# Kernel tuning notes

Hardware: AMD Instinct MI355X
Metric: run time of the kernel (lower is better)

## Reference

```python
"""Hybrid post-norm decoder layer stack (DeepNorm residual scaling).

Each layer is ONE mixer sub-layer with three parallel branches fed by the same
residual-stream input x (already LayerNorm-ed by the previous layer's post-norm):
  A) mLSTM matrix memory (xLSTM), chunkwise-parallel with running-max stabiliser
  B) short gated depthwise width-3 causal convolution (LFM2 / Hymba style)
  C) 4-head cross-attention into 256 fixed memory tokens
One combined input projection supplies every branch's q/k/v/gates, a SiLU gate
path per branch and three per-channel sigmoid merge gates. Each branch is
projected to D_MODEL, the branches are merged by their sigmoid gates and summed,
then one output projection; x <- LayerNorm(alpha * x + sublayer(x)).

Inputs:  x (BATCH, SEQ, D_MODEL), mem (BATCH, MEM_LEN, D_MODEL), per-layer params
         stacked on a leading DEPTH axis.
Output:  (BATCH, SEQ, D_MODEL)
"""
import jax, jax.numpy as jnp
from jax import lax
import numpy as np

D_MODEL = 4096
BATCH = 4
SEQ = 2048
DEPTH = 1

MEM_LEN = 256
M_HEADS = 8
M_QK_DIM = 256
M_V_DIM = 512
M_QK = M_HEADS * M_QK_DIM
M_V = M_HEADS * M_V_DIM
CHUNK = 64
F_BIAS_LO = 3.0
F_BIAS_HI = 6.0
CONV_WIDTH = 2048
CONV_K = 3
X_HEADS = 4
X_HEAD_DIM = 512
X_W = X_HEADS * X_HEAD_DIM
N_BRANCH = 3
SPLIT_SIZES = (M_QK, M_QK, M_V, M_V, M_V, M_HEADS, M_HEADS,
               CONV_WIDTH, CONV_WIDTH, CONV_WIDTH, CONV_WIDTH,
               X_W, X_W, N_BRANCH * D_MODEL)
VALUE_SLOTS = (2, 9)
F_SLOT = 6
D_IN = sum(SPLIT_SIZES)
DEEPNORM_ALPHA = (2 * DEPTH) ** 0.25
DEEPNORM_BETA = (8 * DEPTH) ** -0.25
LN_EPS = 1e-5


def _layernorm(x, w, b):
    xf = x.astype(jnp.float32)
    mu = xf.mean(-1, keepdims=True)
    var = jnp.mean(jnp.square(xf - mu), -1, keepdims=True)
    return ((xf - mu) * lax.rsqrt(var + LN_EPS)).astype(x.dtype) * w + b


def _mlstm_chunk(carry, inp):
    c_st, n_st, m_st = carry
    q, k, v, ig, lf = inp
    L = q.shape[2]
    b = jnp.cumsum(lf, axis=-1)
    g = b[..., -1]
    causal = jnp.tril(jnp.ones((L, L), dtype=bool))
    log_d = jnp.where(causal, b[..., :, None] - b[..., None, :] + ig[..., None, :], -jnp.inf)
    m_inter = b + m_st[..., None]
    m_t = jnp.maximum(log_d.max(-1), m_inter)
    s = jnp.einsum('bhtk,bhjk->bhtj', q, k) * jnp.exp(log_d - m_t[..., None])
    inter = jnp.exp(m_inter - m_t)
    num = jnp.einsum('bhtj,bhjv->bhtv', s, v) + inter[..., None] * jnp.einsum('bhtk,bhkv->bhtv', q, c_st)
    den = s.sum(-1) + inter * jnp.einsum('bhtk,bhk->bht', q, n_st)
    h = num / jnp.maximum(jnp.abs(den), jnp.exp(-m_t))[..., None]
    w = g[..., None] - b + ig
    m_new = jnp.maximum(g + m_st, w.max(-1))
    decay = jnp.exp(g + m_st - m_new)
    wk = jnp.exp(w - m_new[..., None])[..., None] * k
    c_new = decay[..., None, None] * c_st + jnp.einsum('bhjk,bhjv->bhkv', wk, v)
    n_new = decay[..., None] * n_st + wk.sum(2)
    return (c_new, n_new, m_new), h


def _mlstm(q, k, v, i_pre, f_pre):
    Bsz, S, H, dk = q.shape
    dv = v.shape[-1]
    nc = S // CHUNK
    f32 = jnp.float32

    def to_chunks(t):
        t = t.astype(f32).reshape((Bsz, nc, CHUNK, H) + t.shape[3:])
        return jnp.moveaxis(jnp.moveaxis(t, 1, 0), 3, 2)

    qc = to_chunks(q) * (dk ** -0.5)
    kc, vc = to_chunks(k), to_chunks(v)
    ic = to_chunks(i_pre)
    fc = jax.nn.log_sigmoid(to_chunks(f_pre))
    init = (jnp.zeros((Bsz, H, dk, dv), f32), jnp.zeros((Bsz, H, dk), f32), jnp.zeros((Bsz, H), f32))
    _, hs = lax.scan(_mlstm_chunk, init, (qc, kc, vc, ic, fc))
    hs = jnp.moveaxis(jnp.moveaxis(hs, 0, 1), 3, 2)
    return hs.reshape(Bsz, S, H, dv)


def _layer(x, mem, w_in, b_in, conv_w, mh_norm_w, w_mem_kv, w_proj_m, w_proj_c, w_proj_x, w_out, ln_w, ln_b):
    Bsz, S, _ = x.shape
    u = x @ w_in + b_in
    idx = [int(t) for t in np.cumsum(SPLIT_SIZES)[:-1]]
    mq, mk, mv, mo, mz, mi, mf, cb, cc, cx, cz, xq, xz, gates = jnp.split(u, idx, axis=-1)

    hm = _mlstm(mq.reshape(Bsz, S, M_HEADS, M_QK_DIM), mk.reshape(Bsz, S, M_HEADS, M_QK_DIM),
                mv.reshape(Bsz, S, M_HEADS, M_V_DIM), mi, mf)
    mu = hm.mean(-1, keepdims=True)
    var = jnp.mean(jnp.square(hm - mu), -1, keepdims=True)
    hm = (hm - mu) * lax.rsqrt(var + LN_EPS)
    hm = hm.reshape(Bsz, S, M_V).astype(x.dtype) * mh_norm_w
    y_m = hm * jax.nn.sigmoid(mo) * jax.nn.silu(mz)

    conv_out = lax.conv_general_dilated(cc * cx, conv_w[:, None, :], window_strides=(1,),
                                        padding=[(CONV_K - 1, 0)],
                                        dimension_numbers=('NWC', 'WIO', 'NWC'),
                                        feature_group_count=CONV_WIDTH)
    y_c = cb * conv_out * jax.nn.silu(cz)

    kv = mem @ w_mem_kv
    k_mem, v_mem = jnp.split(kv, 2, axis=-1)
    q = xq.reshape(Bsz, S, X_HEADS, X_HEAD_DIM)
    k_mem = k_mem.reshape(Bsz, -1, X_HEADS, X_HEAD_DIM)
    v_mem = v_mem.reshape(Bsz, -1, X_HEADS, X_HEAD_DIM)
    scores = jnp.einsum('bshd,bmhd->bhsm', q, k_mem).astype(jnp.float32) * (X_HEAD_DIM ** -0.5)
    p = jax.nn.softmax(scores, axis=-1).astype(x.dtype)
    attn = jnp.einsum('bhsm,bmhd->bshd', p, v_mem).reshape(Bsz, S, X_W)
    y_x = attn * jax.nn.silu(xz)

    g_m, g_c, g_x = jnp.split(jax.nn.sigmoid(gates), N_BRANCH, axis=-1)
    merged = g_m * (y_m @ w_proj_m) + g_c * (y_c @ w_proj_c) + g_x * (y_x @ w_proj_x)
    out = merged @ w_out
    return _layernorm(DEEPNORM_ALPHA * x + out, ln_w, ln_b)


def setup_inputs(seed: int = 0) -> dict:
    key = jax.random.key(seed)
    ks = jax.random.split(key, 14)
    nrm = jax.random.normal
    beta = DEEPNORM_BETA
    col_scale = jnp.concatenate([jnp.full((s,), beta if i in VALUE_SLOTS else 1.0, jnp.float32)
                                 for i, s in enumerate(SPLIT_SIZES)])
    w_in = nrm(ks[0], (DEPTH, D_MODEL, D_IN), jnp.float32) * (D_MODEL ** -0.5) * col_scale
    f_off = sum(SPLIT_SIZES[:F_SLOT])
    b_in = 0.01 * nrm(ks[1], (DEPTH, D_IN), jnp.float32)
    b_in = b_in.at[:, f_off:f_off + M_HEADS].add(jnp.linspace(F_BIAS_LO, F_BIAS_HI, M_HEADS))
    conv_w = nrm(ks[2], (DEPTH, CONV_K, CONV_WIDTH), jnp.float32) * (CONV_K ** -0.5)
    mh_norm_w = 1.0 + 0.02 * nrm(ks[3], (DEPTH, M_V), jnp.float32)
    kv_scale = jnp.concatenate([jnp.ones((X_W,), jnp.float32), jnp.full((X_W,), beta, jnp.float32)])
    w_mem_kv = nrm(ks[4], (DEPTH, D_MODEL, 2 * X_W), jnp.float32) * (D_MODEL ** -0.5) * kv_scale
    w_proj_m = nrm(ks[5], (DEPTH, M_V, D_MODEL), jnp.float32) * (M_V ** -0.5) * beta
    w_proj_c = nrm(ks[6], (DEPTH, CONV_WIDTH, D_MODEL), jnp.float32) * (CONV_WIDTH ** -0.5) * beta
    w_proj_x = nrm(ks[7], (DEPTH, X_W, D_MODEL), jnp.float32) * (X_W ** -0.5) * beta
    w_out = nrm(ks[8], (DEPTH, D_MODEL, D_MODEL), jnp.float32) * (D_MODEL ** -0.5) * beta
    ln_w = 1.0 + 0.02 * nrm(ks[9], (DEPTH, D_MODEL), jnp.float32)
    ln_b = 0.02 * nrm(ks[10], (DEPTH, D_MODEL), jnp.float32)
    x = nrm(ks[11], (BATCH, SEQ, D_MODEL), jnp.float32)
    mem = nrm(ks[12], (BATCH, MEM_LEN, D_MODEL), jnp.float32)
    return {"x": x, "mem": mem, "w_in": w_in, "b_in": b_in, "conv_w": conv_w,
            "mh_norm_w": mh_norm_w, "w_mem_kv": w_mem_kv, "w_proj_m": w_proj_m,
            "w_proj_c": w_proj_c, "w_proj_x": w_proj_x, "w_out": w_out,
            "ln_w": ln_w, "ln_b": ln_b}


def reference(x, mem, w_in, b_in, conv_w, mh_norm_w, w_mem_kv, w_proj_m, w_proj_c, w_proj_x, w_out, ln_w, ln_b):
    for l in range(DEPTH):
        x = _layer(x, mem, w_in[l], b_in[l], conv_w[l], mh_norm_w[l], w_mem_kv[l],
                   w_proj_m[l], w_proj_c[l], w_proj_x[l], w_out[l], ln_w[l], ln_b[l])
    return x
```

## Files before the change

### kernel.hip

```cpp
#include <hip/hip_runtime.h>
#include <cstdio>
#include <cstdint>

#define LAS __attribute__((address_space(3)))
#define GAS __attribute__((address_space(1)))
typedef unsigned short bf16_t;
typedef short bf16x8 __attribute__((ext_vector_type(8)));
typedef float f32x4 __attribute__((ext_vector_type(4)));
typedef float f32x2 __attribute__((ext_vector_type(2)));
typedef unsigned u32x4 __attribute__((ext_vector_type(4)));
typedef unsigned u32x2 __attribute__((ext_vector_type(2)));

constexpr int NB = 4, SEQ = 2048, T = NB * SEQ, D = 4096;
constexpr int DIN = 40976, NU = 41216;
constexpr int MEMLEN = 256, TM = NB * MEMLEN;
constexpr int UQ = 0, UK = 2048, UV = 4096, UO = 8192, UZ = 12288, UCB = 16384, UCC = 18432, UCX = 20480, UCZ = 22528,
              UXQ = 24576, UXZ = 26624, UG = 28672, UI = 40960, UF = 40968;
constexpr float LN_EPS = 1e-5f;
constexpr float DN_ALPHA = 1.189207115002721f;

constexpr size_t MiB = 1u << 20;
constexpr size_t WS_CTL = 0, CTL_ZERO_BYTES = 1 * MiB;
constexpr size_t WS_BU = 1 * MiB;
constexpr size_t WS_XB = 2 * MiB;
constexpr size_t WS_MEMB = 66 * MiB;
constexpr size_t WS_WINT = 74 * MiB;
constexpr size_t WS_WKVT = 396 * MiB;
constexpr size_t WS_WPMT = 428 * MiB;
constexpr size_t WS_WPCXT = 460 * MiB;
constexpr size_t WS_WOT = 492 * MiB;
constexpr size_t WS_U = 524 * MiB;
constexpr size_t WS_KMEM = 1168 * MiB;
constexpr size_t WS_VT = 1172 * MiB;
constexpr size_t WS_SC = 1176 * MiB;
constexpr size_t WS_PB = 1208 * MiB;
constexpr size_t WS_HRAW = 1224 * MiB;
constexpr size_t WS_YM = 1288 * MiB;
constexpr size_t WS_YCX = 1352 * MiB;
constexpr size_t WS_MERGED = 1416 * MiB;
constexpr size_t WS_END = 1480 * MiB;
constexpr int CW_BAR = 4096;

constexpr int RING_BYTES = 131072;
constexpr int LDSCTL_OFF = RING_BYTES, MISC_OFF = LDSCTL_OFF + 320;
constexpr int EPI_OFF = RING_BYTES + 1024, EPI_WAVE_BYTES = 16 * 144;
constexpr int LDS_BYTES = 163840;
static_assert(EPI_OFF + 8 * EPI_WAVE_BYTES <= LDS_BYTES, "LDS map");
constexpr int NWAVES = 8;

typedef __bf16 bf16x2_t __attribute__((ext_vector_type(2)));
__device__ __forceinline__ unsigned cvt_pk_bf16_asm(float lo, float hi) { unsigned r; asm("v_cvt_pk_bf16_f32 %0, %1, %2" : "=v"(r) : "v"(lo), "v"(hi)); return r; }
__device__ __forceinline__ unsigned cvt_pk_bf16(float lo, float hi) { const bf16x2_t v = __builtin_convertvector((f32x2){lo, hi}, bf16x2_t); return __builtin_bit_cast(unsigned, v); }
__device__ __forceinline__ float bf_lo(unsigned w) { return __uint_as_float(w << 16); }
__device__ __forceinline__ float bf_hi(unsigned w) { return __uint_as_float(w & 0xffff0000u); }
__device__ __forceinline__ float bf2f(bf16_t h) { return __uint_as_float(((unsigned)h) << 16); }
__device__ __forceinline__ float sigmoidf_(float x) { return __builtin_amdgcn_rcpf(1.0f + __expf(-x)); }
__device__ __forceinline__ float wave_sum(float v) {
#pragma unroll
    for (int o = 1; o < 64; o <<= 1) v += __shfl_xor(v, o);
    return v;
}
__device__ __forceinline__ float wave_max(float v) {
#pragma unroll
    for (int o = 1; o < 64; o <<= 1) v = fmaxf(v, __shfl_xor(v, o));
    return v;
}
#define LDS_WAIT() asm volatile("s_waitcnt lgkmcnt(0)" ::: "memory")
#define VM_WAIT() asm volatile("s_waitcnt vmcnt(0)" ::: "memory")

namespace pg8 {
constexpr int BM = 256, BK = 64, HALF = 128, HTB = HALF * BK * 2, STAGE_BYTES = 8 * HTB;
__host__ __device__ __forceinline__ int lds_byte(int r, int c) { const int st = (r >> 4) * 2 + (c >> 5), rr = r & 15, cc = c & 31, ob = rr * 64 + cc * 2; return st * 1024 + (ob ^ (((ob >> 9) & 1) << 5)); }
__host__ __device__ __forceinline__ void stage_rc(int b, int& R, int& C) { const int st = b / 1024, sb = b % 1024, swz = sb ^ (((sb >> 9) & 1) << 5); R = (st >> 1) * 16 + swz / 64; C = (st & 1) * 32 + (swz % 64) / 2; }
__host__ __device__ __forceinline__ int perm32(int rho) { const int n = rho >> 4, i = rho & 15; return 8 * (i >> 2) + 4 * n + (i & 3); }

struct Unit { const char* A; const char* B; int nt, pm, pn, kind; };

__device__ __forceinline__ bool tile_map(long L, int nM, int nN, int& pm, int& pn) {
    const int nwg = nM * nN; if (L >= nwg) return false;
    int wgid = (int)L; { const int q = nwg / 8, r = nwg % 8, xcd = wgid % 8, off = wgid / 8; wgid = (xcd < r ? xcd * (q + 1) : r * (q + 1) + (xcd - r) * q) + off; }
    const int nig = 8 * nN, gid = wgid / nig, fm = gid * 8, gsz = (nM - fm) < 8 ? (nM - fm) : 8;
    pm = fm + ((wgid % nig) % gsz); pn = (wgid % nig) / gsz; return true;
}

template <class Epi, class Sched, bool ALIGN_EPI, bool SP2, bool APACK, bool BPACK>
__device__ __forceinline__ void gemm_phase(LAS unsigned char* lds, const int lda, const int ldb, const Sched& S, const Epi& E) {
    const int tid = threadIdx.x, wid = __builtin_amdgcn_readfirstlane(tid >> 6), lane = tid & 63, wr = wid >> 2, wc = wid & 3, fr = lane & 15, fq = lane >> 4;
    unsigned voffA[2], voffB[2];
#pragma unroll
    for (int i = 0; i < 2; ++i) { int R, C; stage_rc(tid * 16 + i * 8192, R, C); const int Rb = Epi::PERM ? ((R & ~31) + perm32(R & 31)) : R;
        voffA[i] = APACK ? (unsigned)(tid * 16 + i * 8192) : (unsigned)(R * lda + C * 2); voffB[i] = BPACK ? (unsigned)(tid * 16 + i * 8192) : (unsigned)(Rb * ldb + C * 2); }
    const size_t kstepA = APACK ? (size_t)16384 : (size_t)(BK * 2), kstepB = BPACK ? (size_t)16384 : (size_t)(BK * 2);
    const size_t hstepA = APACK ? (size_t)lda : (size_t)HALF * lda, hstepB = BPACK ? (size_t)ldb : (size_t)HALF * ldb;
    const unsigned ldsw = (unsigned)wid * 1024u;
    const int aoff = lds_byte(wr * 64 + fr, fq * 8), boff = lds_byte(wc * 32 + fr, fq * 8);
#define PG8_SA(b, h) (((b) * 2 + (h)) * HTB)
#define PG8_SB(b, h) ((4 + (b) * 2 + (h)) * HTB)
#define PG8_STAGE(bufoff, gbase, voff) do { _Pragma("unroll") for (int _i = 0; _i < 2; ++_i) \
        __builtin_amdgcn_global_load_lds((const unsigned*)((const char*)(gbase) + (voff)[_i]), (LAS unsigned*)(lds + (bufoff) + ldsw + _i * 8192), 16, 0, 0); } while (0)
#define PG8_LDA(dst, b, h) do { _Pragma("unroll") for (int m = 0; m < 4; ++m) _Pragma("unroll") for (int k = 0; k < 2; ++k) dst[m][k] = *(const LAS bf16x8*)(lds + PG8_SA(b, h) + aoff + m * 2048 + k * 1024); } while (0)
#define PG8_LDB(dst, b, h) do { _Pragma("unroll") for (int n = 0; n < 2; ++n) _Pragma("unroll") for (int k = 0; k < 2; ++k) dst[n][k] = *(const LAS bf16x8*)(lds + PG8_SB(b, h) + boff + n * 2048 + k * 1024); } while (0)
#define PG8_MMA(ai, bj, At, Bt) do { __builtin_amdgcn_s_setprio(1); _Pragma("unroll") for (int m = 0; m < 4; ++m) _Pragma("unroll") for (int n = 0; n < 2; ++n) _Pragma("unroll") for (int k = 0; k < 2; ++k) \
        acc[ai][bj][m][n] = __builtin_amdgcn_mfma_f32_16x16x32_bf16(Bt[n][k], At[m][k], acc[ai][bj][m][n], 0, 0, 0); __builtin_amdgcn_s_setprio(0); } while (0)
#define PG8_WAIT_V(n) asm volatile("s_waitcnt vmcnt(" #n ")" ::: "memory")
#define PG8_WAIT_L(n) asm volatile("s_waitcnt lgkmcnt(" #n ")" ::: "memory")
#define PG8_BAR __builtin_amdgcn_s_barrier()
#define PG8_SCHED __builtin_amdgcn_sched_barrier(0)
    Unit cur, nxt; int ui = 0;
    if (!S.next(0, cur)) return;
    f32x4 acc[2][2][4][2];
#pragma unroll
    for (int a = 0; a < 2; ++a)
#pragma unroll
        for (int b = 0; b < 2; ++b)
#pragma unroll
            for (int m = 0; m < 4; ++m)
#pragma unroll
                for (int n = 0; n < 2; ++n) acc[a][b][m][n] = (f32x4){0.f, 0.f, 0.f, 0.f};
    bf16x8 At[4][2], B0[2][2], B1[2][2];
    const char* cA = cur.A; const char* cB = cur.B;
    if constexpr (SP2) {
        PG8_STAGE(PG8_SB(0, 0), cB, voffB); PG8_STAGE(PG8_SB(0, 1), cB + hstepB, voffB); PG8_STAGE(PG8_SA(0, 0), cA, voffA); PG8_STAGE(PG8_SA(0, 1), cA + hstepA, voffA);
        if (wr == 1) PG8_BAR;
        PG8_WAIT_V(2); PG8_BAR;
        PG8_STAGE(PG8_SB(1, 0), cB + kstepB, voffB); PG8_STAGE(PG8_SA(1, 0), cA + kstepA, voffA); PG8_STAGE(PG8_SB(1, 1), cB + hstepB + kstepB, voffB);
        PG8_WAIT_V(6); PG8_BAR;
    } else {
        PG8_STAGE(PG8_SB(0, 0), cB, voffB); PG8_STAGE(PG8_SA(0, 0), cA, voffA); PG8_STAGE(PG8_SB(0, 1), cB + hstepB, voffB); PG8_STAGE(PG8_SA(0, 1), cA + hstepA, voffA);
        if (wr == 1) PG8_BAR;
        PG8_WAIT_V(4); PG8_BAR;
        PG8_STAGE(PG8_SB(1, 0), cB + kstepB, voffB); PG8_STAGE(PG8_SA(1, 0), cA + kstepA, voffA); PG8_STAGE(PG8_SB(1, 1), cB + hstepB + kstepB, voffB);
        PG8_WAIT_V(6); PG8_BAR;
    }
    for (;;) {
        const bool has_next = S.next(ui + 1, nxt);
        const char* nA = has_next ? nxt.A : cA; const char* nB = has_next ? nxt.B : cB;
        const int nt = cur.nt;
#pragma clang loop unroll(disable)
        for (int t = 0; t < nt; t += 2) {
            const bool last = (t == nt - 2);
            const char* a1 = cA + (size_t)(t + 1) * kstepA;
            const char* a2 = last ? nA : cA + (size_t)(t + 2) * kstepA; const char* b2 = last ? nB : cB + (size_t)(t + 2) * kstepB;
            const char* a3 = a2 + kstepA; const char* b3 = b2 + kstepB;
            if constexpr (SP2) {
            PG8_LDB(B0, 0, 0); PG8_LDB(B1, 0, 1); PG8_SCHED; PG8_LDA(At, 0, 0); PG8_STAGE(PG8_SA(1, 1), a1 + hstepA, voffA);
            PG8_WAIT_V(8); PG8_WAIT_L(0); PG8_BAR; PG8_MMA(0, 0, At, B0); PG8_MMA(0, 1, At, B1); PG8_BAR; PG8_SCHED;
            PG8_LDA(At, 0, 1); PG8_STAGE(PG8_SB(0, 0), b2, voffB); PG8_STAGE(PG8_SB(0, 1), b2 + hstepB, voffB); PG8_STAGE(PG8_SA(0, 0), a2, voffA);
            PG8_WAIT_V(8); PG8_WAIT_L(0); PG8_BAR; PG8_MMA(1, 0, At, B0); PG8_MMA(1, 1, At, B1); PG8_BAR; PG8_SCHED;
            PG8_LDB(B0, 1, 0); PG8_LDB(B1, 1, 1); PG8_SCHED; PG8_LDA(At, 1, 0); PG8_STAGE(PG8_SA(0, 1), a2 + hstepA, voffA);
            PG8_WAIT_V(8); PG8_WAIT_L(0); PG8_BAR; PG8_MMA(0, 0, At, B0); PG8_MMA(0, 1, At, B1); PG8_BAR; PG8_SCHED;
            PG8_LDA(At, 1, 1); PG8_STAGE(PG8_SB(1, 0), b3, voffB); PG8_STAGE(PG8_SB(1, 1), b3 + hstepB, voffB); PG8_STAGE(PG8_SA(1, 0), a3, voffA);
            PG8_WAIT_V(8); PG8_WAIT_L(0); PG8_BAR; PG8_MMA(1, 0, At, B0); PG8_MMA(1, 1, At, B1); PG8_BAR; PG8_SCHED;
            } else {
            PG8_LDB(B0, 0, 0); PG8_SCHED; PG8_LDA(At, 0, 0); PG8_STAGE(PG8_SA(1, 1), a1 + hstepA, voffA);
            PG8_WAIT_L(8); PG8_BAR; PG8_WAIT_L(0); PG8_MMA(0, 0, At, B0); PG8_BAR; PG8_SCHED;
            PG8_LDB(B1, 0, 1); PG8_STAGE(PG8_SB(0, 0), b2, voffB);
            PG8_BAR; PG8_WAIT_L(0); PG8_MMA(0, 1, At, B1); PG8_BAR;
            PG8_LDA(At, 0, 1); PG8_STAGE(PG8_SA(0, 0), a2, voffA);
            PG8_BAR; PG8_WAIT_L(0); PG8_MMA(1, 0, At, B0); PG8_BAR; PG8_SCHED;
            PG8_STAGE(PG8_SB(0, 1), b2 + hstepB, voffB);
            PG8_WAIT_V(6); PG8_BAR; PG8_MMA(1, 1, At, B1); PG8_BAR;
            PG8_LDB(B0, 1, 0); PG8_SCHED; PG8_LDA(At, 1, 0); PG8_STAGE(PG8_SA(0, 1), a2 + hstepA, voffA);
            PG8_WAIT_L(8); PG8_BAR; PG8_WAIT_L(0); PG8_MMA(0, 0, At, B0); PG8_BAR; PG8_SCHED;
            PG8_LDB(B1, 1, 1); PG8_STAGE(PG8_SB(1, 0), b3, voffB);
            PG8_BAR; PG8_WAIT_L(0); PG8_MMA(0, 1, At, B1); PG8_BAR;
            PG8_LDA(At, 1, 1); PG8_STAGE(PG8_SA(1, 0), a3, voffA);
            PG8_BAR; PG8_WAIT_L(0); PG8_MMA(1, 0, At, B0); PG8_BAR; PG8_SCHED;
            PG8_STAGE(PG8_SB(1, 1), b3 + hstepB, voffB);
            PG8_WAIT_V(6); PG8_BAR; PG8_MMA(1, 1, At, B1); PG8_BAR;
            }
        }
        if constexpr (ALIGN_EPI) { if (wr == 0) PG8_BAR; }
        E(acc, cur, wr, wc, fr, fq);
        if (!has_next) break;
        if (!(Epi::KEEP && cur.kind != 2)) {
#pragma unroll
        for (int a = 0; a < 2; ++a)
#pragma unroll
            for (int b = 0; b < 2; ++b)
#pragma unroll
                for (int m = 0; m < 4; ++m)
#pragma unroll
                    for (int n = 0; n < 2; ++n) acc[a][b][m][n] = (f32x4){0.f, 0.f, 0.f, 0.f};
        }
        cur = nxt; cA = nA; cB = nB; ++ui;
        if constexpr (ALIGN_EPI) { if (wr == 1) PG8_BAR; }
    }
    PG8_WAIT_V(0);
    if constexpr (!ALIGN_EPI) { if (wr == 0) PG8_BAR; }
    PG8_BAR;
#undef PG8_SA
#undef PG8_SB
#undef PG8_STAGE
#undef PG8_LDA
#undef PG8_LDB
#undef PG8_MMA
#undef PG8_WAIT_V
#undef PG8_WAIT_L
#undef PG8_BAR
#undef PG8_SCHED
}
}
using pg8::Unit;
constexpr size_t PKB = 16384;
__device__ __forceinline__ size_t pk_off(int row, int col, int ktiles) { return ((size_t)(row >> 7) * ktiles + (col >> 6)) * PKB + pg8::lds_byte(row & 127, col & 63); }

#define XB_TMO      128
#define XB_XCNT(j)  (256  + 64 * (j))
#define XB_XSUB(j)  (1280 + 64 * (j))
#define XB_XGEN(j)  (2304 + 64 * (j))
#define XB_TOP      3328
#define XB_TOPGEN   3392
#define XCD_BAR_WORDS 3456
#define XB_SPIN_CAP (1u << 18)

__device__ __forceinline__ unsigned xb_ld(unsigned* p)              { return __hip_atomic_load(p, __ATOMIC_RELAXED, __HIP_MEMORY_SCOPE_AGENT); }
__device__ __forceinline__ unsigned xb_add(unsigned* p, unsigned v) { return __hip_atomic_fetch_add(p, v, __ATOMIC_RELAXED, __HIP_MEMORY_SCOPE_AGENT); }
__device__ __forceinline__ unsigned xb_xcc_id() { return (unsigned)__builtin_amdgcn_s_getreg((3 << 11) | 20) & 0xFu; }
#define XB_SPIN(cond, bar) do { unsigned _sp = 0; while (cond) { __builtin_amdgcn_s_sleep(1); \
    if ((++_sp & 255u) == 0u) { if (xb_ld(&(bar)[XB_TMO])) break; if (_sp > XB_SPIN_CAP) { atomicAdd(&(bar)[XB_TMO], 1u); break; } } } } while (0)

struct XcdBarrier { unsigned* bar; unsigned x; volatile LAS unsigned* st; };

__device__ __forceinline__ XcdBarrier xcd_barrier_post(unsigned* bar, volatile LAS unsigned* st) {
    XcdBarrier b; b.bar = bar; b.x = xb_xcc_id(); b.st = st;
    if (threadIdx.x == 0) (void)xb_add(&bar[XB_XCNT(b.x)], 1u);
    return b;
}
__device__ __forceinline__ void xcd_barrier_complete(unsigned* bar, unsigned x, unsigned& nloc, unsigned& nx) {
    const unsigned G = gridDim.x * gridDim.y * gridDim.z;
    unsigned sum, cnt, mine, sp = 0u;
    for (;;) {
        sum = 0u; cnt = 0u; mine = 0u;
#pragma unroll
        for (unsigned j = 0; j < 16; ++j) { const unsigned c = xb_ld(&bar[XB_XCNT(j)]); sum += c; cnt += (c > 0u) ? 1u : 0u; mine = (j == x) ? c : mine; }
        if (sum == G) break;
        __builtin_amdgcn_s_sleep(1);
        if ((++sp & 255u) == 0u) { if (xb_ld(&bar[XB_TMO])) break; if (sp > XB_SPIN_CAP) { atomicAdd(&bar[XB_TMO], 1u); break; } }
    }
    nloc = mine > 0u ? mine : 1u; nx = cnt > 0u ? cnt : 1u;
}
__device__ __forceinline__ void xcd_barrier(const XcdBarrier& b) {
    asm volatile("s_waitcnt vmcnt(0)" ::: "memory");
    __syncthreads();
    if (threadIdx.x == 0) {
        unsigned* bar = b.bar;
        __builtin_amdgcn_s_waitcnt(0);
        unsigned nloc = b.st[0], nx = b.st[1];
        if (nloc == 0u) { xcd_barrier_complete(bar, b.x, nloc, nx); b.st[0] = nloc; b.st[1] = nx; }
        const unsigned old = xb_add(&bar[XB_XSUB(b.x)], 1u);
        const unsigned gen = old / nloc;
        if (old + 1u == (gen + 1u) * nloc) {
            __builtin_amdgcn_fence(__ATOMIC_RELEASE, "agent");
            asm volatile("s_waitcnt vmcnt(0)" ::: "memory");
            const unsigned og = xb_add(&bar[XB_TOP], 1u);
            const unsigned tg = og / nx;
            if (og + 1u == (tg + 1u) * nx) xb_add(&bar[XB_TOPGEN], 1u);
            else XB_SPIN(xb_ld(&bar[XB_TOPGEN]) == tg, bar);
            __builtin_amdgcn_fence(__ATOMIC_ACQUIRE, "agent");
            xb_add(&bar[XB_XGEN(b.x)], 1u);
            asm volatile("s_waitcnt vmcnt(0)" ::: "memory");
        } else {
            XB_SPIN(xb_ld(&bar[XB_XGEN(b.x)]) == gen, bar);
            __builtin_amdgcn_fence(__ATOMIC_ACQUIRE, "agent");
            asm volatile("s_waitcnt vmcnt(0)" ::: "memory");
        }
    }
    __syncthreads();
}

struct Params {
    const float *x, *mem, *w_in, *b_in, *conv_w, *mh_norm_w, *w_mem_kv, *w_proj_m, *w_proj_c, *w_proj_x, *w_out, *ln_w, *ln_b;
    float* out; unsigned char* ws;
    int ph_lo, ph_hi;
};

__device__ __forceinline__ void transpose_item_pk(const float* src, size_t src_ld, int col0, int ncv, unsigned char* img, int ktiles, int n0, int k0, LAS unsigned* scr, int lane, int kdst_off = 0) {
    const float* sp = src + (size_t)k0 * src_ld + col0 + lane;
    if (ncv > 0) {
        float a[32], b[32];
#pragma unroll
        for (int i = 0; i < 32; ++i) { a[i] = 0.f; b[i] = 0.f; if (lane < ncv) { a[i] = __builtin_nontemporal_load(sp + (size_t)(2 * i) * src_ld); b[i] = __builtin_nontemporal_load(sp + (size_t)(2 * i + 1) * src_ld); } }
#pragma unroll
        for (int i = 0; i < 32; ++i) scr[i * 66 + lane] = cvt_pk_bf16_asm(a[i], b[i]);
    } else {
#pragma unroll 8
        for (int i = 0; i < 32; ++i) scr[i * 66 + lane] = 0u;
    }
    LDS_WAIT(); asm volatile("" ::: "memory");
    const int rr = lane >> 2, ch = lane & 3;
    unsigned char* blk = img + ((size_t)(2 * (n0 >> 8)) * ktiles + ((k0 + kdst_off) >> 6)) * PKB;
    const int wcs = (n0 >> 6) & 3;
#pragma unroll
    for (int sub = 0; sub < 8; ++sub) {
        const int grp = sub >> 2, np = (sub >> 1) & 1, k32 = sub & 1;
        const int nl = 32 * grp + 8 * (rr >> 2) + 4 * np + (rr & 3);
        const LAS unsigned* s = scr + (16 * k32 + 4 * ch) * 66 + nl;
        u32x4 o; o.x = s[0]; o.y = s[66]; o.z = s[132]; o.w = s[198];
        const int rho = 32 * wcs + 16 * np + rr;
        *(u32x4*)(blk + (size_t)grp * ktiles * PKB + pg8::lds_byte(rho, 32 * k32 + 8 * ch)) = o;
    }
    LDS_WAIT(); asm volatile("" ::: "memory");
}
__device__ __forceinline__ void cvt_item_pk(const float* src, unsigned char* img, int item, int lane) {
    const int rg = item >> 5, cg4 = item & 31, rr = lane >> 2, ch = lane & 3, row = rg * 16 + rr;
    f32x4 a[4], b[4];
#pragma unroll
    for (int q = 0; q < 4; ++q) { const int col = (cg4 * 4 + q) * 32 + 8 * ch;
        a[q] = __builtin_nontemporal_load((const f32x4*)(src + (size_t)row * 4096 + col)); b[q] = __builtin_nontemporal_load((const f32x4*)(src + (size_t)row * 4096 + col + 4)); }
#pragma unroll
    for (int q = 0; q < 4; ++q) { const int col = (cg4 * 4 + q) * 32 + 8 * ch;
        u32x4 o; o.x = cvt_pk_bf16_asm(a[q][0], a[q][1]); o.y = cvt_pk_bf16_asm(a[q][2], a[q][3]); o.z = cvt_pk_bf16_asm(b[q][0], b[q][1]); o.w = cvt_pk_bf16_asm(b[q][2], b[q][3]);
        *(u32x4*)(img + pk_off(row, col, 64)) = o; }
}
__device__ __forceinline__ void p0_prologue(const Params& p, LAS unsigned char* lds, int gw, int NGW, int wave, int lane) {
    LAS unsigned* scr = (LAS unsigned*)(lds + wave * 8448);
    unsigned char* ws = p.ws;
    constexpr int I_IN = 64 * 644, I_KV = 64 * 64, I_PM = 64 * 64, I_PC = 32 * 64, I_PX = 32 * 64, I_O = 64 * 64;
    constexpr int NITEMS = I_IN + I_KV + I_PM + I_PC + I_PX + I_O;
    for (int it = gw; it < NITEMS; it += NGW) {
        int r = it;
        if (r < I_IN) { const int kb = r / 644, nb = r % 644, n0 = nb * 64; int col0, ncv;
            if (n0 < 16384) { col0 = n0; ncv = 64; } else if (n0 < 40960) { col0 = n0 + 16; ncv = 64; } else if (n0 == 40960) { col0 = 16384; ncv = 16; } else { col0 = 0; ncv = 0; }
            transpose_item_pk(p.w_in, DIN, col0, ncv, ws + WS_WINT, 64, n0, kb * 64, scr, lane); continue; }
        r -= I_IN;
        if (r < I_KV) { transpose_item_pk(p.w_mem_kv, 4096, (r % 64) * 64, 64, ws + WS_WKVT, 64, (r % 64) * 64, (r / 64) * 64, scr, lane); continue; }
        r -= I_KV;
        if (r < I_PM) { transpose_item_pk(p.w_proj_m, 4096, (r % 64) * 64, 64, ws + WS_WPMT, 64, (r % 64) * 64, (r / 64) * 64, scr, lane); continue; }
        r -= I_PM;
        if (r < I_PC) { transpose_item_pk(p.w_proj_c, 4096, (r % 64) * 64, 64, ws + WS_WPCXT, 64, (r % 64) * 64, (r / 64) * 64, scr, lane); continue; }
        r -= I_PC;
        if (r < I_PX) { transpose_item_pk(p.w_proj_x, 4096, (r % 64) * 64, 64, ws + WS_WPCXT, 64, (r % 64) * 64, (r / 64) * 64, scr, lane, 2048); continue; }
        r -= I_PX;
        transpose_item_pk(p.w_out, 4096, (r % 64) * 64, 64, ws + WS_WOT, 64, (r % 64) * 64, (r / 64) * 64, scr, lane);
    }
    for (int it = gw; it < (T / 16) * 32; it += NGW) cvt_item_pk(p.x, ws + WS_XB, it, lane);
    for (int it = gw; it < (TM / 16) * 32; it += NGW) cvt_item_pk(p.mem, ws + WS_MEMB, it, lane);
    float* BU = (float*)(ws + WS_BU);
    for (int c = gw * 64 + lane; c < NU; c += NGW * 64) {
        float v = 0.f;
        if (c < 16384) v = p.b_in[c]; else if (c < 40960) v = p.b_in[c + 16]; else if (c < 40976) v = p.b_in[16384 + (c - 40960)];
        BU[c] = v;
    }
}

__device__ __forceinline__ int act_of(int c0) {
    if (c0 >= UO && c0 < UZ) return 1;
    if (c0 >= UZ && c0 < UCB) return 2;
    if (c0 >= UCZ && c0 < UXQ) return 2;
    if (c0 >= UXZ && c0 < UG) return 2;
    if (c0 >= UG && c0 < UI) return 1;
    return 0;
}
struct SchedP1 {
    int G, c; const char *xb, *memb, *wint, *wkvt;
    __device__ __forceinline__ bool next(int i, Unit& u) const {
        long L = (long)i * G + c;
        if (L < 5152) { pg8::tile_map(L, 32, 161, u.pm, u.pn); u.A = xb + (size_t)u.pm * (128 * PKB); u.B = wint + (size_t)u.pn * (128 * PKB); u.nt = 64; u.kind = 0; return true; }
        L -= 5152;
        if (L < 64) { u.pm = (int)L / 16; u.pn = (int)L % 16; u.A = memb + (size_t)u.pm * (128 * PKB); u.B = wkvt + (size_t)u.pn * (128 * PKB); u.nt = 64; u.kind = 1; return true; }
        return false;
    }
};
struct EpiP1 {
    static constexpr bool PERM = true, KEEP = false;
    bf16_t* U; const float* bU; bf16_t* KMEM; bf16_t* VT; LAS unsigned char* lds;
    __device__ __forceinline__ void operator()(f32x4 (&acc)[2][2][4][2], const Unit& u, int wr, int wc, int fr, int fq) const {
        asm volatile("" : "+v"(fr), "+v"(fq));
#if defined(MK_PROBE_EPI_OFF)
        if (u.kind != 77) return;
#endif
        const int row0 = wr * 64 + fr, col0 = wc * 64 + 8 * fq;
        if (u.kind == 1 && u.pn >= 8) {
            bf16_t* vb = VT + (size_t)((u.pn - 8) * 256 + col0) * 1024 + u.pm * 256 + row0;
#pragma unroll
            for (int ai = 0; ai < 2; ++ai)
#pragma unroll
                for (int m = 0; m < 4; ++m)
#pragma unroll
                    for (int bj = 0; bj < 2; ++bj)
#pragma unroll
                        for (int n = 0; n < 2; ++n)
#pragma unroll
                            for (int j = 0; j < 4; j += 2) { const unsigned w = cvt_pk_bf16(acc[ai][bj][m][n][j], acc[ai][bj][m][n][j + 1]);
                                bf16_t* q = vb + (size_t)(bj * 32 + 4 * n + j) * 1024 + ai * 128 + m * 16;
                                q[0] = (bf16_t)(w & 0xffffu); q[1024] = (bf16_t)(w >> 16); }
            return;
        }
        bf16_t* base; int ldc; const float* bias; int act = 0; float sc = 1.f;
        if (u.kind == 0) { const int c0 = u.pn * 256; base = U + (size_t)u.pm * 256 * NU + c0; ldc = NU; bias = bU + c0; act = act_of(c0); if (c0 < UK) sc = 0.0625f; }
        else { base = KMEM + (size_t)u.pm * 256 * 2048 + u.pn * 256; ldc = 2048; bias = nullptr; }
        f32x4 bv[2][2];
#pragma unroll
        for (int bj = 0; bj < 2; ++bj)
#pragma unroll
            for (int n = 0; n < 2; ++n) bv[bj][n] = bias ? *(const f32x4*)(bias + col0 + bj * 32 + 4 * n) : (f32x4){0.f, 0.f, 0.f, 0.f};
        const int wid = wr * 4 + wc, lane = fr + 16 * fq;
        LAS unsigned char* stg = lds + EPI_OFF + wid * EPI_WAVE_BYTES;
        LAS unsigned char* wp = stg + fr * 144 + fq * 16;
        const LAS unsigned char* rp = stg + (lane >> 3) * 144 + (lane & 7) * 16;
        bf16_t* gp = base + (size_t)(wr * 64 + (lane >> 3)) * ldc + wc * 64 + (lane & 7) * 8;
#pragma unroll
        for (int ai = 0; ai < 2; ++ai)
#pragma unroll
            for (int m = 0; m < 4; ++m) {
#pragma unroll
                for (int bj = 0; bj < 2; ++bj) { f32x4 v0 = acc[ai][bj][m][0] + bv[bj][0], v1 = acc[ai][bj][m][1] + bv[bj][1];
                    if (act) {
#pragma unroll
                        for (int j = 0; j < 4; ++j) { const float s0 = sigmoidf_(v0[j]), s1 = sigmoidf_(v1[j]); v0[j] = (act == 1) ? s0 : v0[j] * s0; v1[j] = (act == 1) ? s1 : v1[j] * s1; } }
                    v0 = v0 * sc; v1 = v1 * sc;
                    u32x4 w; w.x = cvt_pk_bf16(v0[0], v0[1]); w.y = cvt_pk_bf16(v0[2], v0[3]); w.z = cvt_pk_bf16(v1[0], v1[1]); w.w = cvt_pk_bf16(v1[2], v1[3]);
                    *(LAS u32x4*)(wp + bj * 64) = w; }
                asm volatile("" ::: "memory");
                const u32x4 o0 = *(const LAS u32x4*)rp, o1 = *(const LAS u32x4*)(rp + 8 * 144);
                asm volatile("" ::: "memory");
                bf16_t* g0 = gp + (size_t)(ai * 128 + m * 16) * ldc;
                __builtin_nontemporal_store(o0, (u32x4*)g0); __builtin_nontemporal_store(o1, (u32x4*)(g0 + (size_t)8 * ldc)); }
    }
};
struct SchedQK {
    int G, c; const char *u, *kmem;
    __device__ __forceinline__ bool next(int i, Unit& un) const {
        const int L = i * G + c; if (L >= 128) return false;
        const int head = L & 3, rt = L >> 2;
        un.pm = rt; un.pn = head; un.A = u + ((size_t)rt * 256 * NU + UXQ + head * 512) * 2; un.B = kmem + ((size_t)(rt >> 3) * 256 * 2048 + head * 512) * 2; un.nt = 8; un.kind = 0; return true;
    }
};
struct EpiSC {
    static constexpr bool PERM = false, KEEP = false;
    float* SC;
    __device__ __forceinline__ void operator()(f32x4 (&acc)[2][2][4][2], const Unit& u, int wr, int wc, int fr, int fq) const {
        asm volatile("" : "+v"(fr), "+v"(fq));
        const float sc = 0.04419417382415922f;
        float* base = SC + (size_t)u.pm * 256 * 1024 + u.pn * 256;
        const int row0 = wr * 64 + fr, col0 = wc * 32 + 4 * fq;
#pragma unroll
        for (int ai = 0; ai < 2; ++ai)
#pragma unroll
            for (int m = 0; m < 4; ++m) { float* rowp = base + (size_t)(row0 + ai * 128 + m * 16) * 1024 + col0;
#pragma unroll
                for (int bj = 0; bj < 2; ++bj)
#pragma unroll
                    for (int n = 0; n < 2; ++n) *(f32x4*)(rowp + bj * 128 + n * 16) = acc[ai][bj][m][n] * sc; }
    }
};
struct SchedPV {
    int G, c; const char *pb, *vt;
    __device__ __forceinline__ bool next(int i, Unit& un) const {
        const int L = i * G + c; if (L >= 256) return false;
        const int n2 = L & 1, head = (L >> 1) & 3, rt = L >> 3;
        un.pm = rt; un.pn = head * 2 + n2; un.A = pb + ((size_t)rt * 256 * 1024 + head * 256) * 2; un.B = vt + ((size_t)(head * 512 + n2 * 256) * 1024 + (rt >> 3) * 256) * 2; un.nt = 4; un.kind = 0; return true;
    }
};
struct EpiPV {
    static constexpr bool PERM = true, KEEP = false;
    const bf16_t* U; bf16_t* YCX;
    __device__ __forceinline__ void operator()(f32x4 (&acc)[2][2][4][2], const Unit& u, int wr, int wc, int fr, int fq) const {
        asm volatile("" : "+v"(fr), "+v"(fq));
        const bf16_t* zb = U + (size_t)u.pm * 256 * NU + UXZ + u.pn * 256;
        const int row0 = wr * 64 + fr, col0 = wc * 32 + 8 * fq;
        const unsigned lane_off = (unsigned)((fr * 64 + fq * 16) ^ (((fr >> 3) & 1) << 5));
        unsigned char* ob = (unsigned char*)YCX + (size_t)(32 + 4 * u.pn + (wc >> 1)) * PKB + (wc & 1) * 1024 + lane_off;
#pragma unroll
        for (int ai = 0; ai < 2; ++ai)
#pragma unroll
            for (int m = 0; m < 4; ++m) { const size_t r = (size_t)(row0 + ai * 128 + m * 16);
#pragma unroll
                for (int bj = 0; bj < 2; ++bj) { const u32x4 z = *(const u32x4*)(zb + r * NU + col0 + bj * 128);
                    const f32x4 v0 = acc[ai][bj][m][0], v1 = acc[ai][bj][m][1];
                    u32x4 w; w.x = cvt_pk_bf16(v0[0] * bf_lo(z.x), v0[1] * bf_hi(z.x)); w.y = cvt_pk_bf16(v0[2] * bf_lo(z.y), v0[3] * bf_hi(z.y));
                    w.z = cvt_pk_bf16(v1[0] * bf_lo(z.z), v1[1] * bf_hi(z.z)); w.w = cvt_pk_bf16(v1[2] * bf_lo(z.w), v1[3] * bf_hi(z.w));
                    *(u32x4*)(ob + ((size_t)(2 * u.pm + ai) * 64 + 2 * bj) * PKB + (size_t)((4 * wr + m) * 2) * 1024) = w; }
                asm volatile("" ::: "memory"); }
    }
};
struct SchedMerge {
    int G, c; const char *ym, *ycx, *wpmt, *wpcxt;
    __device__ __forceinline__ bool next(int i, Unit& u) const {
        const int r = i / 3, br = i - 3 * r;
        if (!pg8::tile_map((long)r * G + c, 32, 16, u.pm, u.pn)) return false;
        u.kind = br;
        if (br == 0) { u.A = ym + (size_t)u.pm * (128 * PKB); u.B = wpmt + (size_t)u.pn * (128 * PKB); u.nt = 64; }
        else { u.A = ycx + (size_t)u.pm * (128 * PKB) + (br == 2 ? 32 * PKB : 0); u.B = wpcxt + (size_t)u.pn * (128 * PKB) + (br == 2 ? 32 * PKB : 0); u.nt = 32; }
        return true;
    }
};
struct EpiMerge {
    static constexpr bool PERM = true, KEEP = true;
    const bf16_t* U; unsigned char* MERGED;
    __device__ __forceinline__ void operator()(f32x4 (&acc)[2][2][4][2], const Unit& u, int wr, int wc, int fr, int fq) const {
        asm volatile("" : "+v"(fr), "+v"(fq));
        const int br = u.kind;
        const bf16_t* gb = U + (size_t)u.pm * 256 * NU + UG + br * 4096 + u.pn * 256;
        const int row0 = wr * 64 + fr, col0 = wc * 64 + 8 * fq;
        unsigned char* mb = MERGED + (size_t)(4 * u.pn + wc) * PKB + (unsigned)((fr * 64 + fq * 16) ^ (((fr >> 3) & 1) << 5));
        const float tiny = 1e-30f;
#pragma unroll
        for (int ai = 0; ai < 2; ++ai)
#pragma unroll
            for (int m = 0; m < 4; ++m) { const size_t r = (size_t)(row0 + ai * 128 + m * 16);
#pragma unroll
                for (int bj = 0; bj < 2; ++bj) { const int cc = col0 + bj * 32;
                    const u32x4 g = *(const u32x4*)(gb + r * NU + cc);
                    float f[8] = {bf_lo(g.x), bf_hi(g.x), bf_lo(g.y), bf_hi(g.y), bf_lo(g.z), bf_hi(g.z), bf_lo(g.w), bf_hi(g.w)};
                    if (br != 0) {
#pragma unroll
                        for (int j = 0; j < 8; ++j) f[j] = fmaxf(f[j], tiny); }
                    if (br != 2) { const u32x4 g2 = *(const u32x4*)(gb + r * NU + cc + 4096);
                        const float d[8] = {bf_lo(g2.x), bf_hi(g2.x), bf_lo(g2.y), bf_hi(g2.y), bf_lo(g2.z), bf_hi(g2.z), bf_lo(g2.w), bf_hi(g2.w)};
#pragma unroll
                        for (int j = 0; j < 8; ++j) f[j] = f[j] * __builtin_amdgcn_rcpf(fmaxf(d[j], tiny)); }
                    f32x4 v0 = acc[ai][bj][m][0], v1 = acc[ai][bj][m][1];
                    v0[0] *= f[0]; v0[1] *= f[1]; v0[2] *= f[2]; v0[3] *= f[3]; v1[0] *= f[4]; v1[1] *= f[5]; v1[2] *= f[6]; v1[3] *= f[7];
                    if (br != 2) { acc[ai][bj][m][0] = v0; acc[ai][bj][m][1] = v1; }
                    else { u32x4 w; w.x = cvt_pk_bf16(v0[0], v0[1]); w.y = cvt_pk_bf16(v0[2], v0[3]); w.z = cvt_pk_bf16(v1[0], v1[1]); w.w = cvt_pk_bf16(v1[2], v1[3]);
                        *(u32x4*)(mb + ((size_t)(2 * u.pm + ai) * 64) * PKB + (size_t)((4 * wr + m) * 2 + bj) * 1024) = w; } }
                asm volatile("" ::: "memory"); }
    }
};
struct SchedOut {
    int G, c; const char *merged, *wot;
    __device__ __forceinline__ bool next(int i, Unit& u) const {
        if (!pg8::tile_map((long)i * G + c, 32, 16, u.pm, u.pn)) return false;
        u.A = merged + (size_t)u.pm * (128 * PKB); u.B = wot + (size_t)u.pn * (128 * PKB); u.nt = 64; u.kind = 0; return true;
    }
};
struct EpiOut {
    static constexpr bool PERM = true, KEEP = false;
    const float* x; float* out;
    __device__ __forceinline__ void operator()(f32x4 (&acc)[2][2][4][2], const Unit& u, int wr, int wc, int fr, int fq) const {
        asm volatile("" : "+v"(fr), "+v"(fq));
        const size_t ob = (size_t)u.pm * 256 * 4096 + u.pn * 256;
        const int row0 = wr * 64 + fr, col0 = wc * 64 + 8 * fq;
#pragma unroll
        for (int ai = 0; ai < 2; ++ai)
#pragma unroll
            for (int m = 0; m < 4; ++m) { const size_t r = (size_t)(row0 + ai * 128 + m * 16);
#pragma unroll
                for (int bj = 0; bj < 2; ++bj)
#pragma unroll
                    for (int n = 0; n < 2; ++n) { const size_t o = ob + r * 4096 + col0 + bj * 32 + n * 4;
                        const f32x4 xv = *(const f32x4*)(x + o);
                        *(f32x4*)(out + o) = xv * DN_ALPHA + acc[ai][bj][m][n]; }
                asm volatile("" ::: "memory"); }
    }
};

__device__ __forceinline__ void conv_phase(const Params& p, int gtid, int NGT) {
    const bf16_t* U = (const bf16_t*)(p.ws + WS_U); bf16_t* YCX = (bf16_t*)(p.ws + WS_YCX);
    for (int idx = gtid; idx < T * 256; idx += NGT) {
        const int t = idx >> 8, c = (idx & 255) * 8, tl = t & (SEQ - 1);
        const bf16_t* row = U + (size_t)t * NU;
        const u32x4 cb = *(const u32x4*)(row + UCB + c), cz = *(const u32x4*)(row + UCZ + c);
        const unsigned cbw[4] = {cb.x, cb.y, cb.z, cb.w}, czw[4] = {cz.x, cz.y, cz.z, cz.w};
        float accv[8];
#pragma unroll
        for (int j = 0; j < 8; ++j) accv[j] = 0.f;
#pragma unroll
        for (int w = 0; w < 3; ++w) {
            const int dt = 2 - w;
            if (tl >= dt) {
                const bf16_t* r2 = row - (size_t)dt * NU;
                const u32x4 a = *(const u32x4*)(r2 + UCC + c), b = *(const u32x4*)(r2 + UCX + c);
                const unsigned aw[4] = {a.x, a.y, a.z, a.w}, bw[4] = {b.x, b.y, b.z, b.w};
                const f32x4 w0 = *(const f32x4*)(p.conv_w + w * 2048 + c), w1 = *(const f32x4*)(p.conv_w + w * 2048 + c + 4);
                const float wv[8] = {w0[0], w0[1], w0[2], w0[3], w1[0], w1[1], w1[2], w1[3]};
#pragma unroll
                for (int j = 0; j < 4; ++j) { accv[2 * j] += wv[2 * j] * (bf_lo(aw[j]) * bf_lo(bw[j])); accv[2 * j + 1] += wv[2 * j + 1] * (bf_hi(aw[j]) * bf_hi(bw[j])); }
            }
        }
        u32x4 o; unsigned ow[4];
#pragma unroll
        for (int j = 0; j < 4; ++j) ow[j] = cvt_pk_bf16(bf_lo(cbw[j]) * accv[2 * j] * bf_lo(czw[j]), bf_hi(cbw[j]) * accv[2 * j + 1] * bf_hi(czw[j]));
        o.x = ow[0]; o.y = ow[1]; o.z = ow[2]; o.w = ow[3];
        *(u32x4*)((unsigned char*)YCX + pk_off(t, c, 64)) = o;
    }
}
__device__ __forceinline__ void softmax_phase(const Params& p, int gw, int NGW, int lane) {
    const float* SC = (const float*)(p.ws + WS_SC); bf16_t* PB = (bf16_t*)(p.ws + WS_PB);
    for (int it = gw; it < T * 4; it += NGW) {
        const f32x4 s = *(const f32x4*)(SC + (size_t)it * 256 + 4 * lane);
        const float mx = wave_max(fmaxf(fmaxf(s[0], s[1]), fmaxf(s[2], s[3])));
        const float e0 = __expf(s[0] - mx), e1 = __expf(s[1] - mx), e2 = __expf(s[2] - mx), e3 = __expf(s[3] - mx);
        const float inv = 1.0f / wave_sum((e0 + e1) + (e2 + e3));
        u32x2 o; o.x = cvt_pk_bf16(e0 * inv, e1 * inv); o.y = cvt_pk_bf16(e2 * inv, e3 * inv);
        *(u32x2*)(PB + (size_t)it * 256 + 4 * lane) = o;
    }
}
__device__ __forceinline__ void ym_phase(const Params& p, int gw, int NGW, int lane) {
    const bf16_t* U = (const bf16_t*)(p.ws + WS_U); const bf16_t* HR = (const bf16_t*)(p.ws + WS_HRAW); bf16_t* YM = (bf16_t*)(p.ws + WS_YM);
    for (int it = gw; it < T * 8; it += NGW) {
        const int t = it >> 3, h = it & 7, c = h * 512 + 8 * lane;
        const u32x4 hv = *(const u32x4*)(HR + (size_t)t * 4096 + c);
        const u32x4 mo = *(const u32x4*)(U + (size_t)t * NU + UO + c), mz = *(const u32x4*)(U + (size_t)t * NU + UZ + c);
        const f32x4 w0 = *(const f32x4*)(p.mh_norm_w + c), w1 = *(const f32x4*)(p.mh_norm_w + c + 4);
        float v[8] = {bf_lo(hv.x), bf_hi(hv.x), bf_lo(hv.y), bf_hi(hv.y), bf_lo(hv.z), bf_hi(hv.z), bf_lo(hv.w), bf_hi(hv.w)};
        float s = 0.f;
#pragma unroll
        for (int j = 0; j < 8; ++j) s += v[j];
        const float mean = wave_sum(s) * (1.0f / 512.0f);
        float q = 0.f;
#pragma unroll
        for (int j = 0; j < 8; ++j) { v[j] -= mean; q += v[j] * v[j]; }
        const float rstd = 1.0f / sqrtf(wave_sum(q) * (1.0f / 512.0f) + LN_EPS);
        const float g[8] = {bf_lo(mo.x) * bf_lo(mz.x), bf_hi(mo.x) * bf_hi(mz.x), bf_lo(mo.y) * bf_lo(mz.y), bf_hi(mo.y) * bf_hi(mz.y),
                            bf_lo(mo.z) * bf_lo(mz.z), bf_hi(mo.z) * bf_hi(mz.z), bf_lo(mo.w) * bf_lo(mz.w), bf_hi(mo.w) * bf_hi(mz.w)};
        const float wv[8] = {w0[0], w0[1], w0[2], w0[3], w1[0], w1[1], w1[2], w1[3]};
        u32x4 o; unsigned ow[4];
#pragma unroll
        for (int j = 0; j < 4; ++j) ow[j] = cvt_pk_bf16(v[2 * j] * rstd * wv[2 * j] * g[2 * j], v[2 * j + 1] * rstd * wv[2 * j + 1] * g[2 * j + 1]);
        o.x = ow[0]; o.y = ow[1]; o.z = ow[2]; o.w = ow[3];
        *(u32x4*)((unsigned char*)YM + pk_off(t, c, 64)) = o;
    }
}
__device__ __forceinline__ void ln_phase(const Params& p, int gw, int NGW, int lane) {
    for (int m = gw; m < T; m += NGW) {
        f32x4* r = (f32x4*)(p.out + (size_t)m * D) + lane;
        f32x4 v[16]; float s = 0.f;
#pragma unroll
        for (int j = 0; j < 16; ++j) { v[j] = r[64 * j]; s += (v[j][0] + v[j][1]) + (v[j][2] + v[j][3]); }
        const float mean = wave_sum(s) * (1.0f / D); float q = 0.f;
#pragma unroll
        for (int j = 0; j < 16; ++j) { v[j] = v[j] - mean; q += (v[j][0] * v[j][0] + v[j][1] * v[j][1]) + (v[j][2] * v[j][2] + v[j][3] * v[j][3]); }
        const float rstd = 1.0f / sqrtf(wave_sum(q) * (1.0f / D) + LN_EPS);
#pragma unroll
        for (int j = 0; j < 16; ++j) { const f32x4 w = *((const f32x4*)p.ln_w + lane + 64 * j), b = *((const f32x4*)p.ln_b + lane + 64 * j); r[64 * j] = v[j] * rstd * w + b; }
    }
}

__device__ __forceinline__ void mlstm_naive(const Params& p, LAS unsigned char* lds, int unit, int wave, int lane) {
    const int s = unit & 7, h = (unit >> 3) & 7, b = unit >> 6;
    LAS float* part = (LAS float*)lds;
    LAS float* pden = part + 2 * 8 * 64;
    const bf16_t* Ub = (const bf16_t*)(p.ws + WS_U) + (size_t)(b * SEQ) * NU;
    bf16_t* HR = (bf16_t*)(p.ws + WS_HRAW) + (size_t)(b * SEQ) * 4096 + h * 512 + s * 64 + lane;
    float C[32], n[32];
#pragma unroll
    for (int d = 0; d < 32; ++d) { C[d] = 0.f; n[d] = 0.f; }
    float m = 0.f;
    for (int t = 0; t < SEQ; ++t) {
        const bf16_t* row = Ub + (size_t)t * NU;
        u32x4 kk[4], qq[4];
#pragma unroll
        for (int j = 0; j < 4; ++j) { kk[j] = *(const u32x4*)(row + UK + h * 256 + wave * 32 + 8 * j); qq[j] = *(const u32x4*)(row + UQ + h * 256 + wave * 32 + 8 * j); }
        const float vv = bf2f(row[UV + h * 512 + s * 64 + lane]);
        const float ig = bf2f(row[UI + h]), fp = bf2f(row[UF + h]);
        const float lf = fminf(fp, 0.f) - log1pf(__expf(-fabsf(fp)));
        const float mn = fmaxf(lf + m, ig), fd = __expf(lf + m - mn), iw = __expf(ig - mn);
        m = mn;
        float num = 0.f, den = 0.f;
#pragma unroll
        for (int j = 0; j < 4; ++j) {
            const unsigned kw[4] = {kk[j].x, kk[j].y, kk[j].z, kk[j].w}, qw[4] = {qq[j].x, qq[j].y, qq[j].z, qq[j].w};
#pragma unroll
            for (int e = 0; e < 4; ++e) {
                const int d = 8 * j + 2 * e;
                const float k0 = iw * bf_lo(kw[e]), k1 = iw * bf_hi(kw[e]), q0 = bf_lo(qw[e]), q1 = bf_hi(qw[e]);
                C[d] = fd * C[d] + k0 * vv; n[d] = fd * n[d] + k0; num += q0 * C[d]; den += q0 * n[d];
                C[d + 1] = fd * C[d + 1] + k1 * vv; n[d + 1] = fd * n[d + 1] + k1; num += q1 * C[d + 1]; den += q1 * n[d + 1];
            }
        }
        const int buf = t & 1;
        part[(buf * 8 + wave) * 64 + lane] = num; if (lane == 0) pden[buf * 8 + wave] = den;
        __syncthreads();
        if (wave == (t & 7)) {
            float nt_ = 0.f, dt_ = 0.f;
#pragma unroll
            for (int w = 0; w < 8; ++w) { nt_ += part[(buf * 8 + w) * 64 + lane]; dt_ += pden[buf * 8 + w]; }
            const float hv = nt_ / fmaxf(fabsf(dt_), __expf(-m));
            HR[(size_t)t * 4096] = (bf16_t)(cvt_pk_bf16(hv, 0.f) & 0xffffu);
        }
    }
    __syncthreads();
}

constexpr int ML_RS = 528, ML_VS = 160;
constexpr int ML_Q = 0, ML_K = 64 * ML_RS, ML_V = 2 * 64 * ML_RS, ML_VSC = ML_V + 64 * ML_VS, ML_CT = ML_VSC + 64 * ML_VS, ML_END = ML_CT + 80 * ML_RS;
static_assert(ML_END <= RING_BYTES, "mLSTM LDS map");
typedef short s16x4 __attribute__((ext_vector_type(4)));
__device__ __forceinline__ bf16x8 tr_pair(const LAS unsigned char* a0, const LAS unsigned char* a1) {
    const s16x4 lo = __builtin_amdgcn_ds_read_tr16_b64_v4i16((LAS s16x4*)a0), hi = __builtin_amdgcn_ds_read_tr16_b64_v4i16((LAS s16x4*)a1);
    return (bf16x8){lo[0], lo[1], lo[2], lo[3], hi[0], hi[1], hi[2], hi[3]};
}
constexpr int ML_TAB_BS = EPI_OFF, ML_TAB_CJ = EPI_OFF + 8192, ML_TAB_CM = EPI_OFF + 16384, ML_TAB_MST = EPI_OFF + 24576;
static_assert(ML_TAB_MST + 256 <= LDS_BYTES, "mLSTM gate tables");
__device__ __forceinline__ void mlstm_unit(const Params& p, LAS unsigned char* lds, int unit, int wave, int lane, int tid) {
    const int s = unit & 7, h = (unit >> 3) & 7, b = unit >> 6;
    const int g = lane >> 4, li = lane & 15, q4 = li >> 2, p4 = lane & 3;
    const int tt = wave >> 1, vh = wave & 1;
    const bf16_t* U = (const bf16_t*)(p.ws + WS_U) + (size_t)(b * SEQ) * NU;
    bf16_t* HR = (bf16_t*)(p.ws + WS_HRAW) + (size_t)(b * SEQ) * 4096 + h * 512 + s * 64;
    const int srow = tid >> 5, sch = tid & 31, vrow = tid >> 3, vch = tid & 7;
    LAS float* tBS = (LAS float*)(lds + ML_TAB_BS); LAS float* tCJ = (LAS float*)(lds + ML_TAB_CJ); LAS float* tCM = (LAS float*)(lds + ML_TAB_CM); LAS float* tMST = (LAS float*)(lds + ML_TAB_MST);
    if (tid < 64) {
        *(LAS u32x4*)(lds + ML_V + tid * ML_VS + 128) = (u32x4){0x3F80u, 0u, 0u, 0u}; *(LAS u32x4*)(lds + ML_V + tid * ML_VS + 144) = (u32x4){0u, 0u, 0u, 0u};
        *(LAS u32x4*)(lds + ML_VSC + tid * ML_VS + 128) = (u32x4){0u, 0u, 0u, 0u}; *(LAS u32x4*)(lds + ML_VSC + tid * ML_VS + 144) = (u32x4){0u, 0u, 0u, 0u};
    }
    for (int cc = wave; cc < SEQ / 64; cc += NWAVES) {
        const size_t tok = (size_t)(cc * 64 + lane);
        const float ig = bf2f(U[tok * NU + UI + h]), fp = bf2f(U[tok * NU + UF + h]);
        const float lf = fminf(fp, 0.f) - log1pf(__expf(-fabsf(fp)));
        float bs = lf;
#pragma unroll
        for (int o = 1; o < 64; o <<= 1) { const float t_ = __shfl_up(bs, o); if (lane >= o) bs += t_; }
        const float Cj = ig - bs; float cm = Cj;
#pragma unroll
        for (int o = 1; o < 64; o <<= 1) { const float t_ = __shfl_up(cm, o); if (lane >= o) cm = fmaxf(cm, t_); }
        tBS[cc * 64 + lane] = bs; tCJ[cc * 64 + lane] = Cj; tCM[cc * 64 + lane] = cm;
    }
    __syncthreads();
    if (tid == 0) { float m = 0.f; for (int c = 0; c < SEQ / 64; ++c) { tMST[c] = m; m = tBS[c * 64 + 63] + fmaxf(tCM[c * 64 + 63], m); } }
    f32x4 cacc[2][5];
#pragma unroll
    for (int a = 0; a < 2; ++a)
#pragma unroll
        for (int v = 0; v < 5; ++v) cacc[a][v] = (f32x4){0.f, 0.f, 0.f, 0.f};
    u32x4 rq[4], rk[4], rv;
#define ML_PREFETCH(c) do { const bf16_t* base_ = U + (size_t)((c) * 64) * NU; \
        _Pragma("unroll") for (int i_ = 0; i_ < 4; ++i_) { rq[i_] = *(const u32x4*)(base_ + (size_t)(srow + 16 * i_) * NU + UQ + h * 256 + sch * 8); \
                                                          rk[i_] = *(const u32x4*)(base_ + (size_t)(srow + 16 * i_) * NU + UK + h * 256 + sch * 8); } \
        rv = *(const u32x4*)(base_ + (size_t)vrow * NU + UV + h * 512 + s * 64 + vch * 8); } while (0)
#define ML_SB __builtin_amdgcn_sched_barrier(0)
#define ML_LDK(dst, jt) do { _Pragma("unroll") for (int ks_ = 0; ks_ < 8; ++ks_) dst[ks_] = *(const LAS bf16x8*)(lds + ML_K + (16 * (jt) + li) * ML_RS + g * 16 + ks_ * 64); } while (0)
#define ML_LDC(dst, vt) do { _Pragma("unroll") for (int ks_ = 0; ks_ < 8; ++ks_) dst[ks_] = *(const LAS bf16x8*)(lds + ML_CT + (16 * (vt) + li) * ML_RS + g * 16 + ks_ * 64); } while (0)
#define ML_MMA8(acc, A, B) do { _Pragma("unroll") for (int ks_ = 0; ks_ < 8; ++ks_) acc = __builtin_amdgcn_mfma_f32_16x16x32_bf16(A[ks_], B[ks_], acc, 0, 0, 0); } while (0)
    ML_PREFETCH(0);
    __syncthreads();
    const int tcol = 16 * tt + li;
    for (int c = 0; c < SEQ / 64; ++c) {
        const float mst = tMST[c], M63 = fmaxf(tCM[c * 64 + 63], mst), decay = __expf(mst - M63);
        const float Mt_t = fmaxf(tCM[c * 64 + tcol], mst), inter_t = __expf(mst - Mt_t), emt_t = __expf(-(tBS[c * 64 + tcol] + Mt_t));
#pragma unroll
        for (int a = 0; a < 2; ++a)
#pragma unroll
            for (int v = 0; v < 5; ++v) { u32x2 w; w.x = cvt_pk_bf16(cacc[a][v][0], cacc[a][v][1]); w.y = cvt_pk_bf16(cacc[a][v][2], cacc[a][v][3]);
                *(LAS u32x2*)(lds + ML_CT + (16 * v + li) * ML_RS + (16 * (2 * wave + a) + 4 * g) * 2) = w; }
#pragma unroll
        for (int i = 0; i < 4; ++i) { *(LAS u32x4*)(lds + ML_Q + (srow + 16 * i) * ML_RS + sch * 16) = rq[i]; *(LAS u32x4*)(lds + ML_K + (srow + 16 * i) * ML_RS + sch * 16) = rk[i]; }
        *(LAS u32x4*)(lds + ML_V + vrow * ML_VS + vch * 16) = rv;
        { const float sc = __expf(tCJ[c * 64 + vrow] - M63); u32x4 o;
          o.x = cvt_pk_bf16(bf_lo(rv.x) * sc, bf_hi(rv.x) * sc); o.y = cvt_pk_bf16(bf_lo(rv.y) * sc, bf_hi(rv.y) * sc);
          o.z = cvt_pk_bf16(bf_lo(rv.z) * sc, bf_hi(rv.z) * sc); o.w = cvt_pk_bf16(bf_lo(rv.w) * sc, bf_hi(rv.w) * sc);
          *(LAS u32x4*)(lds + ML_VSC + vrow * ML_VS + vch * 16) = o; }
        if (tid < 64) *(LAS bf16_t*)(lds + ML_VSC + tid * ML_VS + 128) = (bf16_t)(cvt_pk_bf16(__expf(tCJ[c * 64 + tid] - M63), 0.f) & 0xffffu);
        __syncthreads();
        { const int cn = (c + 1 < SEQ / 64) ? c + 1 : c; ML_PREFETCH(cn); }
        bf16x8 Bq[8], A0[8], A1[8]; f32x4 sacc[4], pacc[3], cj4[4];
#pragma unroll
        for (int j = 0; j < 4; ++j) sacc[j] = (f32x4){0.f, 0.f, 0.f, 0.f};
#pragma unroll
        for (int a = 0; a < 3; ++a) pacc[a] = (f32x4){0.f, 0.f, 0.f, 0.f};
#pragma unroll
        for (int ks = 0; ks < 8; ++ks) Bq[ks] = *(const LAS bf16x8*)(lds + ML_Q + tcol * ML_RS + g * 16 + ks * 64);
        ML_LDK(A0, 0); ML_SB;
        ML_LDK(A1, 1); ML_MMA8(sacc[0], A0, Bq); ML_SB;
        ML_LDK(A0, 2); ML_MMA8(sacc[1], A1, Bq); ML_SB;
        ML_LDK(A1, 3); ML_MMA8(sacc[2], A0, Bq); ML_SB;
        ML_LDC(A0, 2 * vh);
#pragma unroll
        for (int jt = 0; jt < 4; ++jt) cj4[jt] = *(const LAS f32x4*)(tCJ + c * 64 + 16 * jt + 4 * g);
        ML_MMA8(sacc[3], A1, Bq); ML_SB;
        ML_LDC(A1, 2 * vh + 1); ML_MMA8(pacc[0], A0, Bq); ML_SB;
        ML_LDC(A0, 4); ML_MMA8(pacc[1], A1, Bq); ML_SB;
        bf16x8 Av[2][3];
#pragma unroll
        for (int ks2 = 0; ks2 < 2; ++ks2)
#pragma unroll
            for (int a = 0; a < 3; ++a) { const int vt = (a == 2) ? 4 : 2 * vh + a;
                const LAS unsigned char* ad = lds + ML_V + (32 * ks2 + 4 * g + q4) * ML_VS + (16 * vt + 4 * p4) * 2;
                Av[ks2][a] = tr_pair(ad, ad + 16 * ML_VS); }
        ML_MMA8(pacc[2], A0, Bq);
        bf16x8 sp[2];
#pragma unroll
        for (int ks2 = 0; ks2 < 2; ++ks2) {
            float sv[8];
#pragma unroll
            for (int e = 0; e < 8; ++e) { const int jt = 2 * ks2 + (e >> 2), j = 16 * jt + 4 * g + (e & 3);
                sv[e] = (j <= tcol) ? sacc[jt][e & 3] * __expf(cj4[jt][e & 3] - Mt_t) : 0.f; }
            const unsigned w0 = cvt_pk_bf16(sv[0], sv[1]), w1 = cvt_pk_bf16(sv[2], sv[3]), w2 = cvt_pk_bf16(sv[4], sv[5]), w3 = cvt_pk_bf16(sv[6], sv[7]);
            sp[ks2] = (bf16x8){(short)(w0 & 0xffff), (short)(w0 >> 16), (short)(w1 & 0xffff), (short)(w1 >> 16), (short)(w2 & 0xffff), (short)(w2 >> 16), (short)(w3 & 0xffff), (short)(w3 >> 16)};
        }
        ML_SB;
        bf16x8 Ck[2], Cv[5];
#pragma unroll
        for (int a = 0; a < 2; ++a) { const LAS unsigned char* ad = lds + ML_K + (8 * g + q4) * ML_RS + (16 * (2 * wave + a) + 4 * p4) * 2; Ck[a] = tr_pair(ad, ad + 4 * ML_RS); }
#pragma unroll
        for (int v = 0; v < 5; ++v) { const LAS unsigned char* ad = lds + ML_VSC + (8 * g + q4) * ML_VS + (16 * v + 4 * p4) * 2; Cv[v] = tr_pair(ad, ad + 4 * ML_VS); }
#pragma unroll
        for (int a = 0; a < 3; ++a) pacc[a] = pacc[a] * inter_t;
#pragma unroll
        for (int ks2 = 0; ks2 < 2; ++ks2)
#pragma unroll
            for (int a = 0; a < 3; ++a) pacc[a] = __builtin_amdgcn_mfma_f32_16x16x32_bf16(Av[ks2][a], sp[ks2], pacc[a], 0, 0, 0);
#pragma unroll
        for (int a = 0; a < 2; ++a)
#pragma unroll
            for (int v = 0; v < 5; ++v) cacc[a][v] = cacc[a][v] * decay;
        ML_SB;
        bf16x8 Dk[2], Dv[5];
#pragma unroll
        for (int a = 0; a < 2; ++a) { const LAS unsigned char* ad = lds + ML_K + (32 + 8 * g + q4) * ML_RS + (16 * (2 * wave + a) + 4 * p4) * 2; Dk[a] = tr_pair(ad, ad + 4 * ML_RS); }
#pragma unroll
        for (int v = 0; v < 5; ++v) { const LAS unsigned char* ad = lds + ML_VSC + (32 + 8 * g + q4) * ML_VS + (16 * v + 4 * p4) * 2; Dv[v] = tr_pair(ad, ad + 4 * ML_VS); }
#pragma unroll
        for (int v = 0; v < 5; ++v)
#pragma unroll
            for (int a = 0; a < 2; ++a) cacc[a][v] = __builtin_amdgcn_mfma_f32_16x16x32_bf16(Ck[a], Cv[v], cacc[a][v], 0, 0, 0);
        { const float den = __shfl(pacc[2][0], li);
          const float inv = 1.0f / fmaxf(fabsf(den), emt_t);
          bf16_t* hp = HR + (size_t)(c * 64 + tcol) * 4096 + 4 * g;
#pragma unroll
          for (int a = 0; a < 2; ++a) { u32x2 w; w.x = cvt_pk_bf16(pacc[a][0] * inv, pacc[a][1] * inv); w.y = cvt_pk_bf16(pacc[a][2] * inv, pacc[a][3] * inv);
              *(u32x2*)(hp + 16 * (2 * vh + a)) = w; } }
        ML_SB;
#pragma unroll
        for (int v = 0; v < 5; ++v)
#pragma unroll
            for (int a = 0; a < 2; ++a) cacc[a][v] = __builtin_amdgcn_mfma_f32_16x16x32_bf16(Dk[a], Dv[v], cacc[a][v], 0, 0, 0);
        __syncthreads();
    }
#undef ML_PREFETCH
#undef ML_SB
#undef ML_LDK
#undef ML_LDC
#undef ML_MMA8
}

__global__ void __launch_bounds__(NWAVES * 64, 2) mk_fwd(Params p) {
    extern __shared__ __attribute__((aligned(16))) unsigned char lds_raw[];
    LAS unsigned char* lds = (LAS unsigned char*)lds_raw;
    volatile LAS unsigned* MISC = (volatile LAS unsigned*)(lds + MISC_OFF);
    const int tid = threadIdx.x, lane = tid & 63, wave = __builtin_amdgcn_readfirstlane(tid >> 6);
    const int G = gridDim.x, bx = blockIdx.x;
    const int vcu = (G % 8 == 0) ? (bx % 8) * (G / 8) + bx / 8 : bx;
    const int gw = vcu * NWAVES + wave, NGW = G * NWAVES;
    unsigned char* ws = p.ws;
    unsigned* ctl = (unsigned*)(ws + WS_CTL);
    for (int u = tid; u < 1024 / 4; u += NWAVES * 64) ((LAS unsigned*)(lds + LDSCTL_OFF))[u] = 0u;
    __syncthreads();
    const bool one_launch = (p.ph_lo == 0 && p.ph_hi >= 8);
    XcdBarrier bar; bar.bar = ctl + CW_BAR; bar.x = 0; bar.st = nullptr;
    if (one_launch) bar = xcd_barrier_post(ctl + CW_BAR, MISC + 8);
    const int lo = p.ph_lo, hi = p.ph_hi;
#define IN(k) (lo <= (k) && (k) < hi)
#ifndef MK_DUP
#define MK_DUP -1
#endif
#define REP(k) for (int rep_ = 0; rep_ < ((MK_DUP) == (k) ? 2 : 1); ++rep_)
#define GRID_BAR() do { if (one_launch) xcd_barrier(bar); } while (0)

    if (IN(0)) { REP(0) p0_prologue(p, lds, gw, NGW, wave, lane); GRID_BAR(); }
    if (IN(1)) {
        SchedP1 S{G, bx, (const char*)(ws + WS_XB), (const char*)(ws + WS_MEMB), (const char*)(ws + WS_WINT), (const char*)(ws + WS_WKVT)};
        EpiP1 E{(bf16_t*)(ws + WS_U), (const float*)(ws + WS_BU), (bf16_t*)(ws + WS_KMEM), (bf16_t*)(ws + WS_VT), lds};
        REP(1) pg8::gemm_phase<EpiP1, SchedP1, true, true, true, true>(lds, 64 * 16384, 64 * 16384, S, E);
        GRID_BAR();
    }
    if (IN(2)) {
        { SchedQK S{G, bx, (const char*)(ws + WS_U), (const char*)(ws + WS_KMEM)}; EpiSC E{(float*)(ws + WS_SC)};
          REP(2) pg8::gemm_phase<EpiSC, SchedQK, true, true, false, false>(lds, NU * 2, 4096, S, E); }
        REP(8) conv_phase(p, vcu * (NWAVES * 64) + tid, G * NWAVES * 64);
        __syncthreads();
        #if defined(MK_NAIVE_MLSTM)
        for (int unit = bx; unit < 256; unit += G) mlstm_naive(p, lds, unit, wave, lane);
#else
        REP(9) for (int unit = vcu; unit < 256; unit += G) mlstm_unit(p, lds, unit, wave, lane, tid);
#endif
        GRID_BAR();
    }
    if (IN(3)) { REP(3) softmax_phase(p, gw, NGW, lane); REP(10) ym_phase(p, gw, NGW, lane); GRID_BAR(); }
    if (IN(4)) {
        SchedPV S{G, bx, (const char*)(ws + WS_PB), (const char*)(ws + WS_VT)}; EpiPV E{(const bf16_t*)(ws + WS_U), (bf16_t*)(ws + WS_YCX)};
        REP(4) pg8::gemm_phase<EpiPV, SchedPV, true, true, false, false>(lds, 2048, 2048, S, E);
        GRID_BAR();
    }
    if (IN(5)) {
        SchedMerge S{G, bx, (const char*)(ws + WS_YM), (const char*)(ws + WS_YCX), (const char*)(ws + WS_WPMT), (const char*)(ws + WS_WPCXT)};
        EpiMerge E{(const bf16_t*)(ws + WS_U), ws + WS_MERGED};
        REP(5) pg8::gemm_phase<EpiMerge, SchedMerge, true, true, true, true>(lds, 64 * 16384, 64 * 16384, S, E);
        GRID_BAR();
    }
    if (IN(6)) {
        SchedOut S{G, bx, (const char*)(ws + WS_MERGED), (const char*)(ws + WS_WOT)}; EpiOut E{p.x, p.out};
        REP(6) pg8::gemm_phase<EpiOut, SchedOut, true, true, true, true>(lds, 64 * 16384, 64 * 16384, S, E);
        GRID_BAR();
    }
    if (IN(7)) ln_phase(p, gw, NGW, lane);
#undef IN
#undef GRID_BAR
}

#ifndef MK_N_LAUNCHES
#define MK_N_LAUNCHES 1
#endif
extern "C" void kernel_launch(void* const* d_in, const int* in_sizes, int n_in, void* d_out, int out_size, void* d_ws, size_t ws_size, hipStream_t stream) {
    static int grid = 0;
    if (grid == 0) {
        if (n_in != 13 || out_size != T * D || ws_size < WS_END) { fprintf(stderr, "kernel_launch: unexpected shapes (n_in %d out %d ws %zu)\n", n_in, out_size, ws_size); grid = -1; return; }
        int dev = 0, cus = 0, per_cu = 0;
        if (hipGetDevice(&dev) != hipSuccess || hipDeviceGetAttribute(&cus, hipDeviceAttributeMultiprocessorCount, dev) != hipSuccess) { grid = -1; return; }
        if (hipFuncSetAttribute((const void*)mk_fwd, hipFuncAttributeMaxDynamicSharedMemorySize, LDS_BYTES) != hipSuccess) { fprintf(stderr, "kernel_launch: hipFuncSetAttribute failed\n"); grid = -1; return; }
        if (hipOccupancyMaxActiveBlocksPerMultiprocessor(&per_cu, (const void*)mk_fwd, NWAVES * 64, LDS_BYTES) != hipSuccess || per_cu < 1)
            fprintf(stderr, "kernel_launch: note: occupancy query reports %d\n", per_cu);
        (void)hipGetLastError();
        grid = cus;
    }
    if (grid < 0) return;
    (void)hipMemsetAsync((char*)d_ws + WS_CTL, 0, CTL_ZERO_BYTES, stream);
    Params p{};
    p.x = (const float*)d_in[0]; p.mem = (const float*)d_in[1]; p.w_in = (const float*)d_in[2]; p.b_in = (const float*)d_in[3];
    p.conv_w = (const float*)d_in[4]; p.mh_norm_w = (const float*)d_in[5]; p.w_mem_kv = (const float*)d_in[6]; p.w_proj_m = (const float*)d_in[7];
    p.w_proj_c = (const float*)d_in[8]; p.w_proj_x = (const float*)d_in[9]; p.w_out = (const float*)d_in[10]; p.ln_w = (const float*)d_in[11]; p.ln_b = (const float*)d_in[12];
    p.out = (float*)d_out; p.ws = (unsigned char*)d_ws;
    if (MK_N_LAUNCHES == 1) { p.ph_lo = 0; p.ph_hi = 8; hipLaunchKernelGGL(mk_fwd, dim3(grid), dim3(NWAVES * 64), LDS_BYTES, stream, p); }
    else for (int k = 0; k < 8; ++k) { p.ph_lo = k; p.ph_hi = k + 1; hipLaunchKernelGGL(mk_fwd, dim3(grid), dim3(NWAVES * 64), LDS_BYTES, stream, p); }
}
```

Before: 3.667 ms.

## Fuse softmax into QK epilogue, overlap attention with conv, use buffer loads

The GEMM staging path switches from global_load_lds with 64-bit pointers to buffer_load_lds with 32-bit offsets into the workspace. The cross-attention softmax moves into the QK GEMM epilogue, which writes bf16 probabilities directly, and the PV GEMM runs in the same phase on 128 blocks. This removes the fp32 score round-trip and two grid barriers. The conv branch is restructured to slide over 16 timesteps per thread and runs on idle blocks while attention proceeds. Some gate activations (sigmoid/SiLU) move from the projection epilogue into ym_phase and the conv. The risk is load imbalance, since the attention blocks also do conv work when no blocks are idle.

```diff
diff --git a/kernel.hip b/kernel.hip
--- a/kernel.hip
+++ b/kernel.hip
@@ -74,7 +74,7 @@
 __host__ __device__ __forceinline__ void stage_rc(int b, int& R, int& C) { const int st = b / 1024, sb = b % 1024, swz = sb ^ (((sb >> 9) & 1) << 5); R = (st >> 1) * 16 + swz / 64; C = (st & 1) * 32 + (swz % 64) / 2; }
 __host__ __device__ __forceinline__ int perm32(int rho) { const int n = rho >> 4, i = rho & 15; return 8 * (i >> 2) + 4 * n + (i & 3); }
 
-struct Unit { const char* A; const char* B; int nt, pm, pn, kind; };
+struct Unit { unsigned A; unsigned B; int nt, pm, pn, kind; };
 
 __device__ __forceinline__ bool tile_map(long L, int nM, int nN, int& pm, int& pn) {
     const int nwg = nM * nN; if (L >= nwg) return false;
@@ -84,20 +84,21 @@
 }
 
 template <class Epi, class Sched, bool ALIGN_EPI, bool SP2, bool APACK, bool BPACK>
-__device__ __forceinline__ void gemm_phase(LAS unsigned char* lds, const int lda, const int ldb, const Sched& S, const Epi& E) {
+__device__ __forceinline__ void gemm_phase(LAS unsigned char* lds, const unsigned char* wsbase, const int lda, const int ldb, const Sched& S, const Epi& E) {
     const int tid = threadIdx.x, wid = __builtin_amdgcn_readfirstlane(tid >> 6), lane = tid & 63, wr = wid >> 2, wc = wid & 3, fr = lane & 15, fq = lane >> 4;
     unsigned voffA[2], voffB[2];
 #pragma unroll
     for (int i = 0; i < 2; ++i) { int R, C; stage_rc(tid * 16 + i * 8192, R, C); const int Rb = Epi::PERM ? ((R & ~31) + perm32(R & 31)) : R;
         voffA[i] = APACK ? (unsigned)(tid * 16 + i * 8192) : (unsigned)(R * lda + C * 2); voffB[i] = BPACK ? (unsigned)(tid * 16 + i * 8192) : (unsigned)(Rb * ldb + C * 2); }
-    const size_t kstepA = APACK ? (size_t)16384 : (size_t)(BK * 2), kstepB = BPACK ? (size_t)16384 : (size_t)(BK * 2);
-    const size_t hstepA = APACK ? (size_t)lda : (size_t)HALF * lda, hstepB = BPACK ? (size_t)ldb : (size_t)HALF * ldb;
+    const unsigned kstepA = APACK ? 16384u : (unsigned)(BK * 2), kstepB = BPACK ? 16384u : (unsigned)(BK * 2);
+    const unsigned hstepA = APACK ? (unsigned)lda : (unsigned)(HALF * lda), hstepB = BPACK ? (unsigned)ldb : (unsigned)(HALF * ldb);
+    const __amdgpu_buffer_rsrc_t rsrc = __builtin_amdgcn_make_buffer_rsrc((void*)wsbase, 0, 0xFFFFFFFFu, 0x00020000);
     const unsigned ldsw = (unsigned)wid * 1024u;
     const int aoff = lds_byte(wr * 64 + fr, fq * 8), boff = lds_byte(wc * 32 + fr, fq * 8);
 #define PG8_SA(b, h) (((b) * 2 + (h)) * HTB)
 #define PG8_SB(b, h) ((4 + (b) * 2 + (h)) * HTB)
-#define PG8_STAGE(bufoff, gbase, voff) do { _Pragma("unroll") for (int _i = 0; _i < 2; ++_i) \
-        __builtin_amdgcn_global_load_lds((const unsigned*)((const char*)(gbase) + (voff)[_i]), (LAS unsigned*)(lds + (bufoff) + ldsw + _i * 8192), 16, 0, 0); } while (0)
+#define PG8_STAGE(bufoff, goff, voff) do { _Pragma("unroll") for (int _i = 0; _i < 2; ++_i) \
+        __builtin_amdgcn_raw_ptr_buffer_load_lds(rsrc, (LAS void*)(lds + (bufoff) + ldsw + _i * 8192), 16, (int)(voff)[_i], (int)(goff), 0, 0); } while (0)
 #define PG8_LDA(dst, b, h) do { _Pragma("unroll") for (int m = 0; m < 4; ++m) _Pragma("unroll") for (int k = 0; k < 2; ++k) dst[m][k] = *(const LAS bf16x8*)(lds + PG8_SA(b, h) + aoff + m * 2048 + k * 1024); } while (0)
 #define PG8_LDB(dst, b, h) do { _Pragma("unroll") for (int n = 0; n < 2; ++n) _Pragma("unroll") for (int k = 0; k < 2; ++k) dst[n][k] = *(const LAS bf16x8*)(lds + PG8_SB(b, h) + boff + n * 2048 + k * 1024); } while (0)
 #define PG8_MMA(ai, bj, At, Bt) do { __builtin_amdgcn_s_setprio(1); _Pragma("unroll") for (int m = 0; m < 4; ++m) _Pragma("unroll") for (int n = 0; n < 2; ++n) _Pragma("unroll") for (int k = 0; k < 2; ++k) \
@@ -118,7 +119,7 @@
 #pragma unroll
                 for (int n = 0; n < 2; ++n) acc[a][b][m][n] = (f32x4){0.f, 0.f, 0.f, 0.f};
     bf16x8 At[4][2], B0[2][2], B1[2][2];
-    const char* cA = cur.A; const char* cB = cur.B;
+    unsigned cA = cur.A, cB = cur.B;
     if constexpr (SP2) {
         PG8_STAGE(PG8_SB(0, 0), cB, voffB); PG8_STAGE(PG8_SB(0, 1), cB + hstepB, voffB); PG8_STAGE(PG8_SA(0, 0), cA, voffA); PG8_STAGE(PG8_SA(0, 1), cA + hstepA, voffA);
         if (wr == 1) PG8_BAR;
@@ -134,14 +135,14 @@
     }
     for (;;) {
         const bool has_next = S.next(ui + 1, nxt);
-        const char* nA = has_next ? nxt.A : cA; const char* nB = has_next ? nxt.B : cB;
+        const unsigned nA = has_next ? nxt.A : cA, nB = has_next ? nxt.B : cB;
         const int nt = cur.nt;
 #pragma clang loop unroll(disable)
         for (int t = 0; t < nt; t += 2) {
             const bool last = (t == nt - 2);
-            const char* a1 = cA + (size_t)(t + 1) * kstepA;
-            const char* a2 = last ? nA : cA + (size_t)(t + 2) * kstepA; const char* b2 = last ? nB : cB + (size_t)(t + 2) * kstepB;
-            const char* a3 = a2 + kstepA; const char* b3 = b2 + kstepB;
+            const unsigned a1 = cA + (unsigned)(t + 1) * kstepA;
+            const unsigned a2 = last ? nA : cA + (unsigned)(t + 2) * kstepA, b2 = last ? nB : cB + (unsigned)(t + 2) * kstepB;
+            const unsigned a3 = a2 + kstepA, b3 = b2 + kstepB;
             if constexpr (SP2) {
             PG8_LDB(B0, 0, 0); PG8_LDB(B1, 0, 1); PG8_SCHED; PG8_LDA(At, 0, 0); PG8_STAGE(PG8_SA(1, 1), a1 + hstepA, voffA);
             PG8_WAIT_V(8); PG8_WAIT_L(0); PG8_BAR; PG8_MMA(0, 0, At, B0); PG8_MMA(0, 1, At, B1); PG8_BAR; PG8_SCHED;
@@ -345,20 +346,17 @@
 }
 
 __device__ __forceinline__ int act_of(int c0) {
-    if (c0 >= UO && c0 < UZ) return 1;
-    if (c0 >= UZ && c0 < UCB) return 2;
-    if (c0 >= UCZ && c0 < UXQ) return 2;
     if (c0 >= UXZ && c0 < UG) return 2;
     if (c0 >= UG && c0 < UI) return 1;
     return 0;
 }
 struct SchedP1 {
-    int G, c; const char *xb, *memb, *wint, *wkvt;
+    int G, c; unsigned xb, memb, wint, wkvt;
     __device__ __forceinline__ bool next(int i, Unit& u) const {
         long L = (long)i * G + c;
-        if (L < 5152) { pg8::tile_map(L, 32, 161, u.pm, u.pn); u.A = xb + (size_t)u.pm * (128 * PKB); u.B = wint + (size_t)u.pn * (128 * PKB); u.nt = 64; u.kind = 0; return true; }
+        if (L < 5152) { pg8::tile_map(L, 32, 161, u.pm, u.pn); u.A = xb + (unsigned)u.pm * (unsigned)(128 * PKB); u.B = wint + (unsigned)u.pn * (unsigned)(128 * PKB); u.nt = 64; u.kind = 0; return true; }
         L -= 5152;
-        if (L < 64) { u.pm = (int)L / 16; u.pn = (int)L % 16; u.A = memb + (size_t)u.pm * (128 * PKB); u.B = wkvt + (size_t)u.pn * (128 * PKB); u.nt = 64; u.kind = 1; return true; }
+        if (L < 64) { u.pm = (int)L / 16; u.pn = (int)L % 16; u.A = memb + (unsigned)u.pm * (unsigned)(128 * PKB); u.B = wkvt + (unsigned)u.pn * (unsigned)(128 * PKB); u.nt = 64; u.kind = 1; return true; }
         return false;
     }
 };
@@ -420,37 +418,71 @@
     }
 };
 struct SchedQK {
-    int G, c; const char *u, *kmem;
+    int G, c; unsigned u, kmem;
     __device__ __forceinline__ bool next(int i, Unit& un) const {
         const int L = i * G + c; if (L >= 128) return false;
         const int head = L & 3, rt = L >> 2;
-        un.pm = rt; un.pn = head; un.A = u + ((size_t)rt * 256 * NU + UXQ + head * 512) * 2; un.B = kmem + ((size_t)(rt >> 3) * 256 * 2048 + head * 512) * 2; un.nt = 8; un.kind = 0; return true;
-    }
-};
-struct EpiSC {
+        un.pm = rt; un.pn = head; un.A = u + (unsigned)(((size_t)rt * 256 * NU + UXQ + head * 512) * 2); un.B = kmem + (unsigned)(((size_t)(rt >> 3) * 256 * 2048 + head * 512) * 2); un.nt = 8; un.kind = 0; return true;
+    }
+};
+struct EpiSoftmax {
     static constexpr bool PERM = false, KEEP = false;
-    float* SC;
+    bf16_t* PB; LAS unsigned char* lds;
     __device__ __forceinline__ void operator()(f32x4 (&acc)[2][2][4][2], const Unit& u, int wr, int wc, int fr, int fq) const {
         asm volatile("" : "+v"(fr), "+v"(fq));
-        const float sc = 0.04419417382415922f;
-        float* base = SC + (size_t)u.pm * 256 * 1024 + u.pn * 256;
+        const float sc = 0.04419417382415922f * 1.4426950408889634f;
+        LAS float* MX = (LAS float*)(lds + EPI_OFF);
+        LAS float* SX = MX + 1024;
+        float mrow[2][4];
+#pragma unroll
+        for (int ai = 0; ai < 2; ++ai)
+#pragma unroll
+            for (int m = 0; m < 4; ++m) { float mx = -3.0e38f;
+#pragma unroll
+                for (int bj = 0; bj < 2; ++bj)
+#pragma unroll
+                    for (int n = 0; n < 2; ++n) { acc[ai][bj][m][n] = acc[ai][bj][m][n] * sc; const f32x4 v = acc[ai][bj][m][n]; mx = fmaxf(mx, fmaxf(fmaxf(v[0], v[1]), fmaxf(v[2], v[3]))); }
+                mx = fmaxf(mx, __shfl_xor(mx, 16)); mx = fmaxf(mx, __shfl_xor(mx, 32));
+                if (fq == 0) MX[(ai * 128 + wr * 64 + m * 16 + fr) * 4 + wc] = mx; }
+        asm volatile("s_waitcnt lgkmcnt(0)" ::: "memory"); __builtin_amdgcn_s_barrier(); asm volatile("" ::: "memory");
+#pragma unroll
+        for (int ai = 0; ai < 2; ++ai)
+#pragma unroll
+            for (int m = 0; m < 4; ++m) { const f32x4 q = *(const LAS f32x4*)(MX + (ai * 128 + wr * 64 + m * 16 + fr) * 4);
+                const float mx = fmaxf(fmaxf(q[0], q[1]), fmaxf(q[2], q[3])); mrow[ai][m] = mx; float s = 0.f;
+#pragma unroll
+                for (int bj = 0; bj < 2; ++bj)
+#pragma unroll
+                    for (int n = 0; n < 2; ++n) { f32x4 v = acc[ai][bj][m][n];
+#pragma unroll
+                        for (int j = 0; j < 4; ++j) { v[j] = __builtin_amdgcn_exp2f(v[j] - mx); s += v[j]; }
+                        acc[ai][bj][m][n] = v; }
+                s += __shfl_xor(s, 16); s += __shfl_xor(s, 32);
+                if (fq == 0) SX[(ai * 128 + wr * 64 + m * 16 + fr) * 4 + wc] = s; }
+        asm volatile("s_waitcnt lgkmcnt(0)" ::: "memory"); __builtin_amdgcn_s_barrier(); asm volatile("" ::: "memory");
+        bf16_t* base = PB + (size_t)u.pm * 256 * 1024 + u.pn * 256;
         const int row0 = wr * 64 + fr, col0 = wc * 32 + 4 * fq;
 #pragma unroll
         for (int ai = 0; ai < 2; ++ai)
 #pragma unroll
-            for (int m = 0; m < 4; ++m) { float* rowp = base + (size_t)(row0 + ai * 128 + m * 16) * 1024 + col0;
+            for (int m = 0; m < 4; ++m) { const f32x4 q = *(const LAS f32x4*)(SX + (ai * 128 + wr * 64 + m * 16 + fr) * 4);
+                const float inv = 1.0f / ((q[0] + q[1]) + (q[2] + q[3]));
+                bf16_t* rowp = base + (size_t)(row0 + ai * 128 + m * 16) * 1024 + col0;
 #pragma unroll
                 for (int bj = 0; bj < 2; ++bj)
 #pragma unroll
-                    for (int n = 0; n < 2; ++n) *(f32x4*)(rowp + bj * 128 + n * 16) = acc[ai][bj][m][n] * sc; }
+                    for (int n = 0; n < 2; ++n) { const f32x4 v = acc[ai][bj][m][n] * inv; u32x2 w; w.x = cvt_pk_bf16(v[0], v[1]); w.y = cvt_pk_bf16(v[2], v[3]);
+                        *(u32x2*)(rowp + bj * 128 + n * 16) = w; } }
+        (void)mrow;
     }
 };
 struct SchedPV {
-    int G, c; const char *pb, *vt;
+    int G, c; unsigned pb, vt;
     __device__ __forceinline__ bool next(int i, Unit& un) const {
-        const int L = i * G + c; if (L >= 256) return false;
+        if (i >= 2 || c >= 128) return false;
+        const int L = c * 2 + i;
         const int n2 = L & 1, head = (L >> 1) & 3, rt = L >> 3;
-        un.pm = rt; un.pn = head * 2 + n2; un.A = pb + ((size_t)rt * 256 * 1024 + head * 256) * 2; un.B = vt + ((size_t)(head * 512 + n2 * 256) * 1024 + (rt >> 3) * 256) * 2; un.nt = 4; un.kind = 0; return true;
+        un.pm = rt; un.pn = head * 2 + n2; un.A = pb + (unsigned)(((size_t)rt * 256 * 1024 + head * 256) * 2); un.B = vt + (unsigned)(((size_t)(head * 512 + n2 * 256) * 1024 + (rt >> 3) * 256) * 2); un.nt = 4; un.kind = 0; return true;
     }
 };
 struct EpiPV {
@@ -476,13 +508,13 @@
     }
 };
 struct SchedMerge {
-    int G, c; const char *ym, *ycx, *wpmt, *wpcxt;
+    int G, c; unsigned ym, ycx, wpmt, wpcxt;
     __device__ __forceinline__ bool next(int i, Unit& u) const {
         const int r = i / 3, br = i - 3 * r;
         if (!pg8::tile_map((long)r * G + c, 32, 16, u.pm, u.pn)) return false;
         u.kind = br;
-        if (br == 0) { u.A = ym + (size_t)u.pm * (128 * PKB); u.B = wpmt + (size_t)u.pn * (128 * PKB); u.nt = 64; }
-        else { u.A = ycx + (size_t)u.pm * (128 * PKB) + (br == 2 ? 32 * PKB : 0); u.B = wpcxt + (size_t)u.pn * (128 * PKB) + (br == 2 ? 32 * PKB : 0); u.nt = 32; }
+        if (br == 0) { u.A = ym + (unsigned)u.pm * (unsigned)(128 * PKB); u.B = wpmt + (unsigned)u.pn * (unsigned)(128 * PKB); u.nt = 64; }
+        else { u.A = ycx + (unsigned)u.pm * (unsigned)(128 * PKB) + (br == 2 ? (unsigned)(32 * PKB) : 0u); u.B = wpcxt + (unsigned)u.pn * (unsigned)(128 * PKB) + (br == 2 ? (unsigned)(32 * PKB) : 0u); u.nt = 32; }
         return true;
     }
 };
@@ -520,10 +552,10 @@
     }
 };
 struct SchedOut {
-    int G, c; const char *merged, *wot;
+    int G, c; unsigned merged, wot;
     __device__ __forceinline__ bool next(int i, Unit& u) const {
         if (!pg8::tile_map((long)i * G + c, 32, 16, u.pm, u.pn)) return false;
-        u.A = merged + (size_t)u.pm * (128 * PKB); u.B = wot + (size_t)u.pn * (128 * PKB); u.nt = 64; u.kind = 0; return true;
+        u.A = merged + (unsigned)u.pm * (unsigned)(128 * PKB); u.B = wot + (unsigned)u.pn * (unsigned)(128 * PKB); u.nt = 64; u.kind = 0; return true;
     }
 };
 struct EpiOut {
@@ -547,39 +579,56 @@
     }
 };
 
-__device__ __forceinline__ void conv_phase(const Params& p, int gtid, int NGT) {
+__device__ __forceinline__ void conv_phase(const Params& p, int gtid, int NGT, int idx_lo, int idx_hi) {
     const bf16_t* U = (const bf16_t*)(p.ws + WS_U); bf16_t* YCX = (bf16_t*)(p.ws + WS_YCX);
-    for (int idx = gtid; idx < T * 256; idx += NGT) {
-        const int t = idx >> 8, c = (idx & 255) * 8, tl = t & (SEQ - 1);
-        const bf16_t* row = U + (size_t)t * NU;
-        const u32x4 cb = *(const u32x4*)(row + UCB + c), cz = *(const u32x4*)(row + UCZ + c);
-        const unsigned cbw[4] = {cb.x, cb.y, cb.z, cb.w}, czw[4] = {cz.x, cz.y, cz.z, cz.w};
-        float accv[8];
-#pragma unroll
-        for (int j = 0; j < 8; ++j) accv[j] = 0.f;
-#pragma unroll
-        for (int w = 0; w < 3; ++w) {
-            const int dt = 2 - w;
-            if (tl >= dt) {
-                const bf16_t* r2 = row - (size_t)dt * NU;
-                const u32x4 a = *(const u32x4*)(r2 + UCC + c), b = *(const u32x4*)(r2 + UCX + c);
-                const unsigned aw[4] = {a.x, a.y, a.z, a.w}, bw[4] = {b.x, b.y, b.z, b.w};
-                const f32x4 w0 = *(const f32x4*)(p.conv_w + w * 2048 + c), w1 = *(const f32x4*)(p.conv_w + w * 2048 + c + 4);
-                const float wv[8] = {w0[0], w0[1], w0[2], w0[3], w1[0], w1[1], w1[2], w1[3]};
-#pragma unroll
-                for (int j = 0; j < 4; ++j) { accv[2 * j] += wv[2 * j] * (bf_lo(aw[j]) * bf_lo(bw[j])); accv[2 * j + 1] += wv[2 * j + 1] * (bf_hi(aw[j]) * bf_hi(bw[j])); }
+    for (int idx = idx_lo + gtid; idx < idx_hi; idx += NGT) {
+        const int t0 = (idx >> 8) * 16, c = (idx & 255) * 8;
+        const bf16_t* row0 = U + (size_t)t0 * NU;
+        const f32x4 wa0 = *(const f32x4*)(p.conv_w + c), wa1 = *(const f32x4*)(p.conv_w + c + 4);
+        const f32x4 wb0 = *(const f32x4*)(p.conv_w + 2048 + c), wb1 = *(const f32x4*)(p.conv_w + 2048 + c + 4);
+        const f32x4 wc0 = *(const f32x4*)(p.conv_w + 4096 + c), wc1 = *(const f32x4*)(p.conv_w + 4096 + c + 4);
+        const float w0[8] = {wa0[0], wa0[1], wa0[2], wa0[3], wa1[0], wa1[1], wa1[2], wa1[3]};
+        const float w1[8] = {wb0[0], wb0[1], wb0[2], wb0[3], wb1[0], wb1[1], wb1[2], wb1[3]};
+        const float w2[8] = {wc0[0], wc0[1], wc0[2], wc0[3], wc1[0], wc1[1], wc1[2], wc1[3]};
+        float pm2[8], pm1[8];
+        if ((t0 & (SEQ - 1)) != 0) {
+            const u32x4 a2 = *(const u32x4*)(row0 - (size_t)2 * NU + UCC + c), b2 = *(const u32x4*)(row0 - (size_t)2 * NU + UCX + c);
+            const u32x4 a1 = *(const u32x4*)(row0 - (size_t)1 * NU + UCC + c), b1 = *(const u32x4*)(row0 - (size_t)1 * NU + UCX + c);
+            const unsigned a2w[4] = {a2.x, a2.y, a2.z, a2.w}, b2w[4] = {b2.x, b2.y, b2.z, b2.w}, a1w[4] = {a1.x, a1.y, a1.z, a1.w}, b1w[4] = {b1.x, b1.y, b1.z, b1.w};
+#pragma unroll
+            for (int j = 0; j < 4; ++j) { pm2[2 * j] = bf_lo(a2w[j]) * bf_lo(b2w[j]); pm2[2 * j + 1] = bf_hi(a2w[j]) * bf_hi(b2w[j]); pm1[2 * j] = bf_lo(a1w[j]) * bf_lo(b1w[j]); pm1[2 * j + 1] = bf_hi(a1w[j]) * bf_hi(b1w[j]); }
+        } else {
+#pragma unroll
+            for (int j = 0; j < 8; ++j) { pm2[j] = 0.f; pm1[j] = 0.f; }
+        }
+#pragma unroll 1
+        for (int tq = 0; tq < 16; tq += 4) {
+            u32x4 cb[4], cc[4], cx[4], cz[4];
+#pragma unroll
+            for (int q = 0; q < 4; ++q) { const bf16_t* row = row0 + (size_t)(tq + q) * NU;
+                cb[q] = *(const u32x4*)(row + UCB + c); cc[q] = *(const u32x4*)(row + UCC + c); cx[q] = *(const u32x4*)(row + UCX + c); cz[q] = *(const u32x4*)(row + UCZ + c); }
+#pragma unroll
+            for (int q = 0; q < 4; ++q) {
+                const unsigned cbw[4] = {cb[q].x, cb[q].y, cb[q].z, cb[q].w}, ccw[4] = {cc[q].x, cc[q].y, cc[q].z, cc[q].w}, cxw[4] = {cx[q].x, cx[q].y, cx[q].z, cx[q].w}, czw[4] = {cz[q].x, cz[q].y, cz[q].z, cz[q].w};
+                float pc[8], o[8];
+#pragma unroll
+                for (int j = 0; j < 4; ++j) { pc[2 * j] = bf_lo(ccw[j]) * bf_lo(cxw[j]); pc[2 * j + 1] = bf_hi(ccw[j]) * bf_hi(cxw[j]); }
+#pragma unroll
+                for (int j = 0; j < 8; ++j) { o[j] = (w0[j] * pm2[j] + w1[j] * pm1[j]) + w2[j] * pc[j]; pm2[j] = pm1[j]; pm1[j] = pc[j]; }
+                u32x4 ov; unsigned ow[4];
+#pragma unroll
+                for (int j = 0; j < 4; ++j) { const float z0 = bf_lo(czw[j]), z1 = bf_hi(czw[j]);
+                    ow[j] = cvt_pk_bf16(bf_lo(cbw[j]) * o[2 * j] * (z0 * sigmoidf_(z0)), bf_hi(cbw[j]) * o[2 * j + 1] * (z1 * sigmoidf_(z1))); }
+                ov.x = ow[0]; ov.y = ow[1]; ov.z = ow[2]; ov.w = ow[3];
+                *(u32x4*)((unsigned char*)YCX + pk_off(t0 + tq + q, c, 64)) = ov;
             }
         }
-        u32x4 o; unsigned ow[4];
-#pragma unroll
-        for (int j = 0; j < 4; ++j) ow[j] = cvt_pk_bf16(bf_lo(cbw[j]) * accv[2 * j] * bf_lo(czw[j]), bf_hi(cbw[j]) * accv[2 * j + 1] * bf_hi(czw[j]));
-        o.x = ow[0]; o.y = ow[1]; o.z = ow[2]; o.w = ow[3];
-        *(u32x4*)((unsigned char*)YCX + pk_off(t, c, 64)) = o;
-    }
-}
-__device__ __forceinline__ void softmax_phase(const Params& p, int gw, int NGW, int lane) {
+    }
+}
+__device__ __forceinline__ void softmax_unit(const Params& p, int rt, int head, int wave, int lane) {
     const float* SC = (const float*)(p.ws + WS_SC); bf16_t* PB = (bf16_t*)(p.ws + WS_PB);
-    for (int it = gw; it < T * 4; it += NGW) {
+    for (int r = wave; r < 256; r += NWAVES) {
+        const int it = (rt * 256 + r) * 4 + head;
         const f32x4 s = *(const f32x4*)(SC + (size_t)it * 256 + 4 * lane);
         const float mx = wave_max(fmaxf(fmaxf(s[0], s[1]), fmaxf(s[2], s[3])));
         const float e0 = __expf(s[0] - mx), e1 = __expf(s[1] - mx), e2 = __expf(s[2] - mx), e3 = __expf(s[3] - mx);
@@ -590,28 +639,32 @@
 }
 __device__ __forceinline__ void ym_phase(const Params& p, int gw, int NGW, int lane) {
     const bf16_t* U = (const bf16_t*)(p.ws + WS_U); const bf16_t* HR = (const bf16_t*)(p.ws + WS_HRAW); bf16_t* YM = (bf16_t*)(p.ws + WS_YM);
-    for (int it = gw; it < T * 8; it += NGW) {
-        const int t = it >> 3, h = it & 7, c = h * 512 + 8 * lane;
-        const u32x4 hv = *(const u32x4*)(HR + (size_t)t * 4096 + c);
-        const u32x4 mo = *(const u32x4*)(U + (size_t)t * NU + UO + c), mz = *(const u32x4*)(U + (size_t)t * NU + UZ + c);
-        const f32x4 w0 = *(const f32x4*)(p.mh_norm_w + c), w1 = *(const f32x4*)(p.mh_norm_w + c + 4);
-        float v[8] = {bf_lo(hv.x), bf_hi(hv.x), bf_lo(hv.y), bf_hi(hv.y), bf_lo(hv.z), bf_hi(hv.z), bf_lo(hv.w), bf_hi(hv.w)};
-        float s = 0.f;
-#pragma unroll
-        for (int j = 0; j < 8; ++j) s += v[j];
-        const float mean = wave_sum(s) * (1.0f / 512.0f);
-        float q = 0.f;
-#pragma unroll
-        for (int j = 0; j < 8; ++j) { v[j] -= mean; q += v[j] * v[j]; }
-        const float rstd = 1.0f / sqrtf(wave_sum(q) * (1.0f / 512.0f) + LN_EPS);
-        const float g[8] = {bf_lo(mo.x) * bf_lo(mz.x), bf_hi(mo.x) * bf_hi(mz.x), bf_lo(mo.y) * bf_lo(mz.y), bf_hi(mo.y) * bf_hi(mz.y),
-                            bf_lo(mo.z) * bf_lo(mz.z), bf_hi(mo.z) * bf_hi(mz.z), bf_lo(mo.w) * bf_lo(mz.w), bf_hi(mo.w) * bf_hi(mz.w)};
-        const float wv[8] = {w0[0], w0[1], w0[2], w0[3], w1[0], w1[1], w1[2], w1[3]};
-        u32x4 o; unsigned ow[4];
-#pragma unroll
-        for (int j = 0; j < 4; ++j) ow[j] = cvt_pk_bf16(v[2 * j] * rstd * wv[2 * j] * g[2 * j], v[2 * j + 1] * rstd * wv[2 * j + 1] * g[2 * j + 1]);
-        o.x = ow[0]; o.y = ow[1]; o.z = ow[2]; o.w = ow[3];
-        *(u32x4*)((unsigned char*)YM + pk_off(t, c, 64)) = o;
+    for (int it0 = gw * 2; it0 < T * 8; it0 += NGW * 2) {
+        u32x4 hv[2], mo[2], mz[2];
+#pragma unroll
+        for (int q = 0; q < 2; ++q) { const int it = it0 + q, t = it >> 3, c = (it & 7) * 512 + 8 * lane;
+            hv[q] = *(const u32x4*)(HR + (size_t)t * 4096 + c); mo[q] = *(const u32x4*)(U + (size_t)t * NU + UO + c); mz[q] = *(const u32x4*)(U + (size_t)t * NU + UZ + c); }
+#pragma unroll
+        for (int q = 0; q < 2; ++q) { const int it = it0 + q, t = it >> 3, c = (it & 7) * 512 + 8 * lane;
+            const f32x4 w0 = *(const f32x4*)(p.mh_norm_w + c), w1 = *(const f32x4*)(p.mh_norm_w + c + 4);
+            float v[8] = {bf_lo(hv[q].x), bf_hi(hv[q].x), bf_lo(hv[q].y), bf_hi(hv[q].y), bf_lo(hv[q].z), bf_hi(hv[q].z), bf_lo(hv[q].w), bf_hi(hv[q].w)};
+            float s = 0.f;
+#pragma unroll
+            for (int j = 0; j < 8; ++j) s += v[j];
+            const float mean = wave_sum(s) * (1.0f / 512.0f);
+            float qq = 0.f;
+#pragma unroll
+            for (int j = 0; j < 8; ++j) { v[j] -= mean; qq += v[j] * v[j]; }
+            const float rstd = 1.0f / sqrtf(wave_sum(qq) * (1.0f / 512.0f) + LN_EPS);
+            const float ov[8] = {bf_lo(mo[q].x), bf_hi(mo[q].x), bf_lo(mo[q].y), bf_hi(mo[q].y), bf_lo(mo[q].z), bf_hi(mo[q].z), bf_lo(mo[q].w), bf_hi(mo[q].w)};
+            const float zv[8] = {bf_lo(mz[q].x), bf_hi(mz[q].x), bf_lo(mz[q].y), bf_hi(mz[q].y), bf_lo(mz[q].z), bf_hi(mz[q].z), bf_lo(mz[q].w), bf_hi(mz[q].w)};
+            const float wv[8] = {w0[0], w0[1], w0[2], w0[3], w1[0], w1[1], w1[2], w1[3]};
+            u32x4 o; unsigned ow[4];
+#pragma unroll
+            for (int j = 0; j < 4; ++j) { const float g0 = sigmoidf_(ov[2 * j]) * (zv[2 * j] * sigmoidf_(zv[2 * j])), g1 = sigmoidf_(ov[2 * j + 1]) * (zv[2 * j + 1] * sigmoidf_(zv[2 * j + 1]));
+                ow[j] = cvt_pk_bf16(v[2 * j] * rstd * wv[2 * j] * g0, v[2 * j + 1] * rstd * wv[2 * j + 1] * g1); }
+            o.x = ow[0]; o.y = ow[1]; o.z = ow[2]; o.w = ow[3];
+            *(u32x4*)((unsigned char*)YM + pk_off(t, c, 64)) = o; }
     }
 }
 __device__ __forceinline__ void ln_phase(const Params& p, int gw, int NGW, int lane) {
@@ -852,38 +905,41 @@
 
     if (IN(0)) { REP(0) p0_prologue(p, lds, gw, NGW, wave, lane); GRID_BAR(); }
     if (IN(1)) {
-        SchedP1 S{G, bx, (const char*)(ws + WS_XB), (const char*)(ws + WS_MEMB), (const char*)(ws + WS_WINT), (const char*)(ws + WS_WKVT)};
+        SchedP1 S{G, bx, (unsigned)WS_XB, (unsigned)WS_MEMB, (unsigned)WS_WINT, (unsigned)WS_WKVT};
         EpiP1 E{(bf16_t*)(ws + WS_U), (const float*)(ws + WS_BU), (bf16_t*)(ws + WS_KMEM), (bf16_t*)(ws + WS_VT), lds};
-        REP(1) pg8::gemm_phase<EpiP1, SchedP1, true, true, true, true>(lds, 64 * 16384, 64 * 16384, S, E);
+        REP(1) pg8::gemm_phase<EpiP1, SchedP1, true, true, true, true>(lds, ws, 64 * 16384, 64 * 16384, S, E);
         GRID_BAR();
     }
     if (IN(2)) {
-        { SchedQK S{G, bx, (const char*)(ws + WS_U), (const char*)(ws + WS_KMEM)}; EpiSC E{(float*)(ws + WS_SC)};
-          REP(2) pg8::gemm_phase<EpiSC, SchedQK, true, true, false, false>(lds, NU * 2, 4096, S, E); }
-        REP(8) conv_phase(p, vcu * (NWAVES * 64) + tid, G * NWAVES * 64);
+        const int NATT = 128;
+        const bool att = bx < NATT;
+        for (int a = bx; a < NATT; a += G) {
+            { SchedQK S{NATT, a, (unsigned)WS_U, (unsigned)WS_KMEM}; EpiSoftmax E{(bf16_t*)(ws + WS_PB), lds};
+              pg8::gemm_phase<EpiSoftmax, SchedQK, true, true, false, false>(lds, ws, NU * 2, 4096, S, E); }
+            VM_WAIT(); __syncthreads();
+            { SchedPV S{NATT, a, (unsigned)WS_PB, (unsigned)WS_VT}; EpiPV E{(const bf16_t*)(ws + WS_U), (bf16_t*)(ws + WS_YCX)};
+              pg8::gemm_phase<EpiPV, SchedPV, true, true, false, false>(lds, ws, 2048, 2048, S, E); }
+        }
+        {
+            const int NIT = (T / 16) * 256, nidle = G > NATT ? G - NATT : 0;
+            const int split = nidle ? NIT : 0;
+            if (!att) conv_phase(p, (bx - NATT) * (NWAVES * 64) + tid, nidle * NWAVES * 64, 0, split);
+            else { const int nb = G < NATT ? G : NATT; conv_phase(p, bx * (NWAVES * 64) + tid, nb * NWAVES * 64, split, NIT); }
+        }
         __syncthreads();
-        #if defined(MK_NAIVE_MLSTM)
-        for (int unit = bx; unit < 256; unit += G) mlstm_naive(p, lds, unit, wave, lane);
-#else
         REP(9) for (int unit = vcu; unit < 256; unit += G) mlstm_unit(p, lds, unit, wave, lane, tid);
-#endif
         GRID_BAR();
     }
-    if (IN(3)) { REP(3) softmax_phase(p, gw, NGW, lane); REP(10) ym_phase(p, gw, NGW, lane); GRID_BAR(); }
-    if (IN(4)) {
-        SchedPV S{G, bx, (const char*)(ws + WS_PB), (const char*)(ws + WS_VT)}; EpiPV E{(const bf16_t*)(ws + WS_U), (bf16_t*)(ws + WS_YCX)};
-        REP(4) pg8::gemm_phase<EpiPV, SchedPV, true, true, false, false>(lds, 2048, 2048, S, E);
+    if (IN(3)) { REP(10) ym_phase(p, gw, NGW, lane); GRID_BAR(); }
+    if (IN(5)) {
+        SchedMerge S{G, bx, (unsigned)WS_YM, (unsigned)WS_YCX, (unsigned)WS_WPMT, (unsigned)WS_WPCXT};
+        EpiMerge E{(const bf16_t*)(ws + WS_U), ws + WS_MERGED};
+        REP(5) pg8::gemm_phase<EpiMerge, SchedMerge, true, true, true, true>(lds, ws, 64 * 16384, 64 * 16384, S, E);
         GRID_BAR();
     }
-    if (IN(5)) {
-        SchedMerge S{G, bx, (const char*)(ws + WS_YM), (const char*)(ws + WS_YCX), (const char*)(ws + WS_WPMT), (const char*)(ws + WS_WPCXT)};
-        EpiMerge E{(const bf16_t*)(ws + WS_U), ws + WS_MERGED};
-        REP(5) pg8::gemm_phase<EpiMerge, SchedMerge, true, true, true, true>(lds, 64 * 16384, 64 * 16384, S, E);
-        GRID_BAR();
-    }
     if (IN(6)) {
-        SchedOut S{G, bx, (const char*)(ws + WS_MERGED), (const char*)(ws + WS_WOT)}; EpiOut E{p.x, p.out};
-        REP(6) pg8::gemm_phase<EpiOut, SchedOut, true, true, true, true>(lds, 64 * 16384, 64 * 16384, S, E);
+        SchedOut S{G, bx, (unsigned)WS_MERGED, (unsigned)WS_WOT}; EpiOut E{p.x, p.out};
+        REP(6) pg8::gemm_phase<EpiOut, SchedOut, true, true, true, true>(lds, ws, 64 * 16384, 64 * 16384, S, E);
         GRID_BAR();
     }
     if (IN(7)) ln_phase(p, gw, NGW, lane);
```

New measurement: 3.591 ms. -2.1%, faster.
